# Kernel optimization log

Hardware: AMD Instinct MI355X
Metric: run time of the kernel (lower is better)

The kernel has to match this reference:

```python
"""Hybrid diffusion / flow-matching trunk: one inference step serving two request groups with shared weights.

Layer i uses token mixer (i mod 3): 0 = differential attention, 1 = bidirectional RWKV-7 time mixing,
2 = windowed grouped-query attention with a per-head sink logit. Every layer is followed by a dense
squared-ReLU MLP. Every sub-layer: pre-RMSNorm, adaLN shift/scale from SiLU(cond) @ ada_w, gated residual.
Context tokens use cond = c_ctx and read only context tokens; latent tokens use cond = c and read
all cached context tokens plus latent tokens (2-D axial rotary on latent q/k only).

Inputs:
  x_prompt   (BATCH, SEQ, D_MODEL)          context tokens of new requests (group i)
  x_sample   (DEC_BATCH, DEC_SEQ, D_MODEL)  noisy latent tokens on a GRID_W-wide grid (group ii)
  cache_da_k / cache_da_v (DEC_BATCH, N_LAYERS_DA, PAST_LEN, DA_HEADS, 2*DA_HEAD_DIM)
  state_rwkv (DEC_BATCH, N_LAYERS_RWKV, 2, RWKV_HEADS, RWKV_HEAD, RWKV_HEAD)   [fwd, bwd] final context states
  cache_swa_k / cache_swa_v (DEC_BATCH, N_LAYERS_SWA, PAST_LEN, SWA_KV_HEADS, SWA_HEAD_DIM)
  c (DEC_BATCH, D_MODEL) conditioning vectors; c_ctx (D_MODEL,) learned context conditioning; weights.
Outputs (tuple):
  y_prompt (BATCH, SEQ, D_MODEL), y_sample (DEC_BATCH, DEC_SEQ, D_MODEL),
  new_da_k, new_da_v (BATCH, N_LAYERS_DA, SEQ, DA_HEADS, 2*DA_HEAD_DIM),
  new_state_rwkv (BATCH, N_LAYERS_RWKV, 2, RWKV_HEADS, RWKV_HEAD, RWKV_HEAD),
  new_swa_k, new_swa_v (BATCH, N_LAYERS_SWA, SEQ, SWA_KV_HEADS, SWA_HEAD_DIM).
"""
import math
import jax, jax.numpy as jnp
from jax import lax

D_MODEL = 1024
BATCH = 32
SEQ = 256
DEPTH = 4
DEC_BATCH = 2
DEC_SEQ = 2048
PAST_LEN = 256

GRID_W = 64
N_MIXERS = 3
N_LAYERS_DA = (DEPTH + 2) // 3
N_LAYERS_RWKV = (DEPTH + 1) // 3
N_LAYERS_SWA = DEPTH // 3
Q_BLOCK = 128
ROPE_BASE = 10000.0
NORM_EPS = 1e-6
D_FF = 4 * D_MODEL
NEG_INF = -1e30
DA_HEAD_DIM = 64
DA_HEADS = D_MODEL // (2 * DA_HEAD_DIM)
RWKV_HEAD = 64
RWKV_HEADS = D_MODEL // RWKV_HEAD
RWKV_DECAY_LORA = 64
RWKV_ICLR_LORA = 64
RWKV_GATE_LORA = 128
RWKV_GN_EPS = 64e-5
SWA_HEAD_DIM = 64
SWA_HEADS = D_MODEL // SWA_HEAD_DIM
SWA_KV_HEADS = SWA_HEADS // 4
SWA_GROUP = SWA_HEADS // SWA_KV_HEADS
WINDOW = 128


f32 = jnp.float32


def rms_norm(x, gain=None):
    xf = x.astype(f32)
    y = xf * lax.rsqrt(jnp.mean(xf * xf, axis=-1, keepdims=True) + NORM_EPS)
    if gain is not None:
        y = y * gain.astype(f32)
    return y.astype(x.dtype)


def modulation(cond, ada_w, ada_b):
    m = jax.nn.silu(cond) @ ada_w + ada_b
    return jnp.split(m[:, None, :], 6, axis=-1)


def adaln(x, shift, scale):
    return rms_norm(x) * (1 + scale) + shift


def squared_relu_mlp(h, w1, w2):
    return jnp.square(jax.nn.relu(h @ w1)) @ w2


def axial_rope(n_tok, head_dim):
    n_rows = n_tok // GRID_W
    rows = jnp.broadcast_to(jnp.arange(n_rows, dtype=f32)[:, None], (n_rows, GRID_W)).reshape(-1)
    cols = jnp.broadcast_to(jnp.arange(GRID_W, dtype=f32)[None, :], (n_rows, GRID_W)).reshape(-1)
    n_freq = head_dim // 4
    inv = ROPE_BASE ** (-jnp.arange(n_freq, dtype=f32) / n_freq)
    ang = jnp.concatenate([rows[:, None] * inv, cols[:, None] * inv], axis=-1)
    return jnp.cos(ang), jnp.sin(ang)


def apply_rope(x, cos, sin):
    shape = (cos.shape[0],) + (1,) * (x.ndim - 3) + (cos.shape[1],)
    cos = cos.reshape(shape)
    sin = sin.reshape(shape)
    x1, x2 = jnp.split(x.astype(f32), 2, axis=-1)
    return jnp.concatenate([x1 * cos - x2 * sin, x2 * cos + x1 * sin], axis=-1).astype(x.dtype)


def map_query_blocks(fn, q):
    b, t = q.shape[:2]
    nb = t // Q_BLOCK
    qb = jnp.moveaxis(q.reshape(b, nb, Q_BLOCK, *q.shape[2:]), 1, 0)
    out = jnp.moveaxis(lax.map(fn, qb), 0, 1)
    return out.reshape(b, t, *out.shape[3:])


def da_project(h, p):
    b, t, _ = h.shape
    q, k, v = jnp.split(h @ p['wqkv'], 3, axis=-1)
    q = rms_norm(q.reshape(b, t, DA_HEADS, 2, DA_HEAD_DIM), p['q_norm'])
    k = rms_norm(k.reshape(b, t, DA_HEADS, 2, DA_HEAD_DIM), p['k_norm'])
    v = v.reshape(b, t, DA_HEADS, 2 * DA_HEAD_DIM)
    return q, k, v


def da_lambda_value(lam, lam_init):
    lp = lam.astype(f32)
    return jnp.exp(jnp.sum(lp[0] * lp[1])) - jnp.exp(jnp.sum(lp[2] * lp[3])) + lam_init


def diff_attention(q, k, v, lam):
    scale = DA_HEAD_DIM ** -0.5

    def block(qb):
        s = jnp.einsum('bqhmd,bshmd->bhmqs', qb, k).astype(f32) * scale
        pr = jax.nn.softmax(s, axis=-1)
        pr = pr[:, :, 0] - lam * pr[:, :, 1]
        return jnp.einsum('bhqs,bshe->bqhe', pr, v).astype(v.dtype)

    return map_query_blocks(block, q)


def da_output(o, p, lam_init):
    b, t = o.shape[:2]
    o = rms_norm(o, p['subln']) * (1.0 - lam_init)
    return o.reshape(b, t, -1) @ p['wo']


def da_context(h, p, lam_init):
    b, t, _ = h.shape
    q, k, v = da_project(h, p)
    lam = da_lambda_value(p['lam'], lam_init)
    o = diff_attention(q, k, v, lam)
    return da_output(o, p, lam_init), k.reshape(b, t, DA_HEADS, 2 * DA_HEAD_DIM), v


def da_latent(h, ctx_k, ctx_v, cos, sin, p, lam_init):
    b = h.shape[0]
    q, k, v = da_project(h, p)
    q = apply_rope(q, cos, sin)
    k = apply_rope(k, cos, sin)
    n_ctx = ctx_k.shape[1]
    keys = jnp.concatenate([ctx_k.reshape(b, n_ctx, DA_HEADS, 2, DA_HEAD_DIM).astype(k.dtype), k], axis=1)
    vals = jnp.concatenate([ctx_v.astype(v.dtype), v], axis=1)
    lam = da_lambda_value(p['lam'], lam_init)
    o = diff_attention(q, keys, vals, lam)
    return da_output(o, p, lam_init)


def swa_project(h, p):
    b, t, _ = h.shape
    nq = SWA_HEADS * SWA_HEAD_DIM
    nk = SWA_KV_HEADS * SWA_HEAD_DIM
    q, k, v = jnp.split(h @ p['wqkv'], [nq, nq + nk], axis=-1)
    q = rms_norm(q.reshape(b, t, SWA_KV_HEADS, SWA_GROUP, SWA_HEAD_DIM), p['q_norm'])
    k = rms_norm(k.reshape(b, t, SWA_KV_HEADS, SWA_HEAD_DIM), p['k_norm'])
    v = v.reshape(b, t, SWA_KV_HEADS, SWA_HEAD_DIM)
    return q, k, v


def swa_context(h, p):
    b, t, _ = h.shape
    q, k, v = swa_project(h, p)
    scale = SWA_HEAD_DIM ** -0.5
    sink = p['sink'].astype(f32).reshape(SWA_KV_HEADS, SWA_GROUP)

    def block(qb):
        s = jnp.einsum('bqjgd,bsjd->bjgqs', qb, k).astype(f32) * scale
        sk = jnp.broadcast_to(sink[None, :, :, None, None], s.shape[:-1] + (1,))
        pr = jax.nn.softmax(jnp.concatenate([s, sk], axis=-1), axis=-1)[..., :-1]
        return jnp.einsum('bjgqs,bsjd->bqjgd', pr, v).astype(v.dtype)

    o = map_query_blocks(block, q)
    return o.reshape(b, t, -1) @ p['wo'], k, v


def swa_latent(h, ctx_k, ctx_v, cos, sin, p):
    b, t, _ = h.shape
    q, k, v = swa_project(h, p)
    q = apply_rope(q, cos, sin)
    k = apply_rope(k, cos, sin)
    scale = SWA_HEAD_DIM ** -0.5
    nb = t // WINDOW
    qb = q.reshape(b, nb, WINDOW, SWA_KV_HEADS, SWA_GROUP, SWA_HEAD_DIM)
    pad = ((0, 0), (WINDOW, WINDOW), (0, 0), (0, 0))
    kp = jnp.pad(k, pad).reshape(b, nb + 2, WINDOW, SWA_KV_HEADS, SWA_HEAD_DIM)
    vp = jnp.pad(v, pad).reshape(b, nb + 2, WINDOW, SWA_KV_HEADS, SWA_HEAD_DIM)
    kband = jnp.concatenate([kp[:, :-2], kp[:, 1:-1], kp[:, 2:]], axis=2)
    vband = jnp.concatenate([vp[:, :-2], vp[:, 1:-1], vp[:, 2:]], axis=2)
    s_loc = jnp.einsum('bnqjgd,bnsjd->bnjgqs', qb, kband).astype(f32) * scale
    qi = jnp.arange(WINDOW)[:, None]
    si = jnp.arange(3 * WINDOW)[None, :]
    rel = si - qi
    in_window = (rel >= 0) & (rel <= 2 * WINDOW)
    key_pos = (jnp.arange(nb)[:, None, None] - 1) * WINDOW + si[None]
    valid = in_window[None] & (key_pos >= 0) & (key_pos < t)
    s_loc = jnp.where(valid[None, :, None, None], s_loc, NEG_INF)
    s_ctx = jnp.einsum('bnqjgd,bljd->bnjgql', qb, ctx_k.astype(q.dtype)).astype(f32) * scale
    sink = p['sink'].astype(f32).reshape(SWA_KV_HEADS, SWA_GROUP)
    sk = jnp.broadcast_to(sink[None, None, :, :, None, None], s_loc.shape[:-1] + (1,))
    n_ctx = ctx_k.shape[1]
    pr = jax.nn.softmax(jnp.concatenate([s_ctx, s_loc, sk], axis=-1), axis=-1)
    o = (jnp.einsum('bnjgql,bljd->bnqjgd', pr[..., :n_ctx], ctx_v.astype(f32))
         + jnp.einsum('bnjgqs,bnsjd->bnqjgd', pr[..., n_ctx:n_ctx + 3 * WINDOW], vband))
    return o.reshape(b, t, -1).astype(h.dtype) @ p['wo']


def token_shift_delta(x):
    xp = jnp.pad(x, ((0, 0), (1, 1), (0, 0)))
    return 0.5 * (xp[:, :-2] + xp[:, 2:]) - x


def wkv_scan(s0, r, w, k, v, a, bb, reverse):
    seq = tuple(jnp.moveaxis(z.astype(f32), 1, 0) for z in (r, w, k, v, a, bb))

    def step(s, inp):
        rt, wt, kt, vt, at, bt = inp
        sa = jnp.einsum('bhvk,bhk->bhv', s, at)
        s = s * wt[:, :, None, :] + sa[..., None] * bt[:, :, None, :] + vt[..., None] * kt[:, :, None, :]
        return s, jnp.einsum('bhvk,bhk->bhv', s, rt)

    s_fin, ys = lax.scan(step, s0.astype(f32), seq, reverse=reverse)
    return s_fin, jnp.moveaxis(ys, 0, 1)


def rwkv_mixer(h, s0, p):
    b, t, d = h.shape
    heads = lambda z: z.reshape(*z.shape[:-1], RWKV_HEADS, RWKV_HEAD)
    xx = token_shift_delta(h)
    xs = h[None] + xx[None] * p['mu'][:, None, None, :]
    r, k, v = jnp.einsum('mbtd,mde->mbte', xs[:3], p['wrkv'])
    xw, xa, xg = xs[3], xs[4], xs[5]
    w_lora = jnp.einsum('zbtr,zrd->zbtd', jnp.tanh(jnp.einsum('btd,zdr->zbtr', xw, p['w1'])), p['w2'])
    w_log = -jax.nn.softplus(-(p['w0'][:, None, None, :] + w_lora).astype(f32)) - 0.5
    decay = jnp.exp(-jnp.exp(w_log))
    a_lora = jnp.einsum('zbtr,zrd->zbtd', jnp.einsum('btd,zdr->zbtr', xa, p['a1']), p['a2'])
    a = jax.nn.sigmoid((p['a0'][:, None, None, :] + a_lora).astype(f32))
    g = jax.nn.sigmoid(xg @ p['g1']) @ p['g2']
    kk = heads((k * p['k_k']).astype(f32))
    kk = kk * lax.rsqrt(jnp.maximum(jnp.sum(kk * kk, axis=-1, keepdims=True), 1e-24))
    kd = heads(k.astype(f32)[None] * (1 + (a - 1) * p['k_a'].astype(f32)))
    b_vec = kk[None] * heads(a)
    r_h = heads(r.astype(f32))
    v_h = heads(v.astype(f32))
    s_f, y_f = wkv_scan(s0[:, 0], r_h, heads(decay[0]), kd[0], v_h, -kk, b_vec[0], False)
    s_b, y_b = wkv_scan(s0[:, 1], r_h, heads(decay[1]), kd[1], v_h, -kk, b_vec[1], True)
    y = y_f + y_b
    mu = jnp.mean(y, axis=-1, keepdims=True)
    var = jnp.mean(jnp.square(y - mu), axis=-1, keepdims=True)
    y = (y - mu) * lax.rsqrt(var + RWKV_GN_EPS) * heads(p['ln_w'].astype(f32)) + heads(p['ln_b'].astype(f32))
    bonus = jnp.sum(r_h[None] * kd * p['r_k'].astype(f32), axis=-1, keepdims=True).sum(axis=0) * v_h
    out = ((y + bonus).reshape(b, t, d).astype(h.dtype) * g) @ p['wo']
    return out, jnp.stack([s_f, s_b], axis=1).astype(h.dtype)


def setup_inputs(seed: int = 0) -> dict:
    key = jax.random.key(seed)
    ks = iter(jax.random.split(key, 64))
    D = D_MODEL

    def nrm(shape, scale):
        return scale * jax.random.normal(next(ks), shape, f32)

    def uni(shape, lo, hi):
        return jax.random.uniform(next(ks), shape, f32, lo, hi)

    nq = SWA_HEADS * SWA_HEAD_DIM
    return {
        'x_prompt': nrm((BATCH, SEQ, D), 1.0),
        'x_sample': nrm((DEC_BATCH, DEC_SEQ, D), 1.0),
        'cache_da_k': nrm((DEC_BATCH, N_LAYERS_DA, PAST_LEN, DA_HEADS, 2 * DA_HEAD_DIM), 1.0),
        'cache_da_v': nrm((DEC_BATCH, N_LAYERS_DA, PAST_LEN, DA_HEADS, 2 * DA_HEAD_DIM), 1.0),
        'state_rwkv': nrm((DEC_BATCH, N_LAYERS_RWKV, 2, RWKV_HEADS, RWKV_HEAD, RWKV_HEAD), 1.0),
        'cache_swa_k': nrm((DEC_BATCH, N_LAYERS_SWA, PAST_LEN, SWA_KV_HEADS, SWA_HEAD_DIM), 1.0),
        'cache_swa_v': nrm((DEC_BATCH, N_LAYERS_SWA, PAST_LEN, SWA_KV_HEADS, SWA_HEAD_DIM), 1.0),
        'c': nrm((DEC_BATCH, D), 1.0),
        'c_ctx': nrm((D,), 1.0),
        'ada_w': nrm((DEPTH, D, 6 * D), 0.5 * D ** -0.5),
        'ada_b': nrm((DEPTH, 6 * D), 0.02),
        'mlp_w1': nrm((DEPTH, D, D_FF), D ** -0.5),
        'mlp_w2': nrm((DEPTH, D_FF, D), D_FF ** -0.5),
        'da_wqkv': nrm((N_LAYERS_DA, D, 3 * D), D ** -0.5),
        'da_q_norm': 1.0 + nrm((N_LAYERS_DA, DA_HEAD_DIM), 0.02),
        'da_k_norm': 1.0 + nrm((N_LAYERS_DA, DA_HEAD_DIM), 0.02),
        'da_lambda': nrm((N_LAYERS_DA, 4, DA_HEAD_DIM), 0.1),
        'da_subln': 1.0 + nrm((N_LAYERS_DA, 2 * DA_HEAD_DIM), 0.02),
        'da_wo': nrm((N_LAYERS_DA, D, D), D ** -0.5),
        'rwkv_mu': uni((N_LAYERS_RWKV, 6, D), 0.0, 1.0),
        'rwkv_wrkv': nrm((N_LAYERS_RWKV, 3, D, D), D ** -0.5),
        'rwkv_w0': uni((N_LAYERS_RWKV, 2, D), -6.0, 1.0),
        'rwkv_w1': nrm((N_LAYERS_RWKV, 2, D, RWKV_DECAY_LORA), D ** -0.5),
        'rwkv_w2': nrm((N_LAYERS_RWKV, 2, RWKV_DECAY_LORA, D), 0.5 * RWKV_DECAY_LORA ** -0.5),
        'rwkv_a0': nrm((N_LAYERS_RWKV, 2, D), 0.1),
        'rwkv_a1': nrm((N_LAYERS_RWKV, 2, D, RWKV_ICLR_LORA), D ** -0.5),
        'rwkv_a2': nrm((N_LAYERS_RWKV, 2, RWKV_ICLR_LORA, D), 0.5 * RWKV_ICLR_LORA ** -0.5),
        'rwkv_g1': nrm((N_LAYERS_RWKV, D, RWKV_GATE_LORA), D ** -0.5),
        'rwkv_g2': nrm((N_LAYERS_RWKV, RWKV_GATE_LORA, D), RWKV_GATE_LORA ** -0.5),
        'rwkv_k_k': 0.85 + nrm((N_LAYERS_RWKV, D), 0.02),
        'rwkv_k_a': 1.0 + nrm((N_LAYERS_RWKV, D), 0.02),
        'rwkv_r_k': nrm((N_LAYERS_RWKV, RWKV_HEADS, RWKV_HEAD), 0.1),
        'rwkv_ln_w': 1.0 + nrm((N_LAYERS_RWKV, D), 0.02),
        'rwkv_ln_b': nrm((N_LAYERS_RWKV, D), 0.02),
        'rwkv_wo': nrm((N_LAYERS_RWKV, D, D), D ** -0.5),
        'swa_wqkv': nrm((N_LAYERS_SWA, D, nq + 2 * SWA_KV_HEADS * SWA_HEAD_DIM), D ** -0.5),
        'swa_q_norm': 1.0 + nrm((N_LAYERS_SWA, SWA_HEAD_DIM), 0.02),
        'swa_k_norm': 1.0 + nrm((N_LAYERS_SWA, SWA_HEAD_DIM), 0.02),
        'swa_sink': nrm((N_LAYERS_SWA, SWA_HEADS), 0.5),
        'swa_wo': nrm((N_LAYERS_SWA, nq, D), nq ** -0.5),
    }


def reference(x_prompt, x_sample, cache_da_k, cache_da_v, state_rwkv, cache_swa_k, cache_swa_v, c,
              c_ctx, ada_w, ada_b, mlp_w1, mlp_w2,
              da_wqkv, da_q_norm, da_k_norm, da_lambda, da_subln, da_wo,
              rwkv_mu, rwkv_wrkv, rwkv_w0, rwkv_w1, rwkv_w2, rwkv_a0, rwkv_a1, rwkv_a2,
              rwkv_g1, rwkv_g2, rwkv_k_k, rwkv_k_a, rwkv_r_k, rwkv_ln_w, rwkv_ln_b, rwkv_wo,
              swa_wqkv, swa_q_norm, swa_k_norm, swa_sink, swa_wo):
    x_ctx = x_prompt
    x_lat = x_sample
    n_lat = x_sample.shape[1]
    cos_da, sin_da = axial_rope(n_lat, DA_HEAD_DIM)
    cos_swa, sin_swa = axial_rope(n_lat, SWA_HEAD_DIM)
    b_ctx = x_prompt.shape[0]
    da_k_list, da_v_list, rwkv_list, swa_k_list, swa_v_list = [], [], [], [], []
    for i in range(DEPTH):
        kind = i % N_MIXERS
        j = i // N_MIXERS
        sh_m_c, sc_m_c, g_m_c, sh_f_c, sc_f_c, g_f_c = modulation(c_ctx[None, :], ada_w[i], ada_b[i])
        sh_m_l, sc_m_l, g_m_l, sh_f_l, sc_f_l, g_f_l = modulation(c, ada_w[i], ada_b[i])
        h_ctx = adaln(x_ctx, sh_m_c, sc_m_c)
        h_lat = adaln(x_lat, sh_m_l, sc_m_l)
        if kind == 0:
            p = {'wqkv': da_wqkv[j], 'q_norm': da_q_norm[j], 'k_norm': da_k_norm[j],
                 'lam': da_lambda[j], 'subln': da_subln[j], 'wo': da_wo[j]}
            lam_init = 0.8 - 0.6 * math.exp(-0.3 * i)
            o_ctx, k_new, v_new = da_context(h_ctx, p, lam_init)
            o_lat = da_latent(h_lat, cache_da_k[:, j], cache_da_v[:, j], cos_da, sin_da, p, lam_init)
            da_k_list.append(k_new)
            da_v_list.append(v_new)
        elif kind == 1:
            p = {'mu': rwkv_mu[j], 'wrkv': rwkv_wrkv[j], 'w0': rwkv_w0[j], 'w1': rwkv_w1[j],
                 'w2': rwkv_w2[j], 'a0': rwkv_a0[j], 'a1': rwkv_a1[j], 'a2': rwkv_a2[j],
                 'g1': rwkv_g1[j], 'g2': rwkv_g2[j], 'k_k': rwkv_k_k[j], 'k_a': rwkv_k_a[j],
                 'r_k': rwkv_r_k[j], 'ln_w': rwkv_ln_w[j], 'ln_b': rwkv_ln_b[j], 'wo': rwkv_wo[j]}
            s_zero = jnp.zeros((b_ctx, 2, RWKV_HEADS, RWKV_HEAD, RWKV_HEAD), f32)
            o_ctx, s_new = rwkv_mixer(h_ctx, s_zero, p)
            o_lat, _ = rwkv_mixer(h_lat, state_rwkv[:, j], p)
            rwkv_list.append(s_new)
        else:
            p = {'wqkv': swa_wqkv[j], 'q_norm': swa_q_norm[j], 'k_norm': swa_k_norm[j],
                 'sink': swa_sink[j], 'wo': swa_wo[j]}
            o_ctx, k_new, v_new = swa_context(h_ctx, p)
            o_lat = swa_latent(h_lat, cache_swa_k[:, j], cache_swa_v[:, j], cos_swa, sin_swa, p)
            swa_k_list.append(k_new)
            swa_v_list.append(v_new)
        x_ctx = x_ctx + g_m_c * o_ctx
        x_lat = x_lat + g_m_l * o_lat
        x_ctx = x_ctx + g_f_c * squared_relu_mlp(adaln(x_ctx, sh_f_c, sc_f_c), mlp_w1[i], mlp_w2[i])
        x_lat = x_lat + g_f_l * squared_relu_mlp(adaln(x_lat, sh_f_l, sc_f_l), mlp_w1[i], mlp_w2[i])
    new_da_k = jnp.stack(da_k_list, axis=1)
    new_da_v = jnp.stack(da_v_list, axis=1)
    new_state_rwkv = jnp.stack(rwkv_list, axis=1)
    new_swa_k = jnp.stack(swa_k_list, axis=1)
    new_swa_v = jnp.stack(swa_v_list, axis=1)
    return (x_ctx, x_lat, new_da_k, new_da_v, new_state_rwkv, new_swa_k, new_swa_v)
```

## Files before the change

### kernel.hip

```cpp
#include <hip/hip_runtime.h>
#include <hip/hip_cooperative_groups.h>
#include <cstdio>
#include <cstdint>
namespace cg = cooperative_groups;
#define DI __device__ __forceinline__
namespace pg8 {
#define PG8_LAS __attribute__((address_space(3)))
typedef unsigned short bf16_t;
typedef short bf16x8 __attribute__((ext_vector_type(8)));
typedef float f32x4 __attribute__((ext_vector_type(4)));
typedef unsigned u32x4 __attribute__((ext_vector_type(4)));
constexpr int BM = 256, BK = 64, HALF = 128, HTB = HALF * BK * 2  , STAGE_BYTES = 8 * HTB, NXCD = 8, WGM = 8;

__host__ __device__ __forceinline__ int lds_byte(int r, int c) { const int st = (r >> 4) * 2 + (c >> 5), rr = r & 15, cc = c & 31, ob = rr * 64 + cc * 2; return st * 1024 + (ob ^ (((ob >> 9) & 1) << 5)); }
__host__ __device__ __forceinline__ void stage_rc(int b, int& R, int& C) { const int st = b / 1024, sb = b % 1024, swz = sb ^ (((sb >> 9) & 1) << 5); R = (st >> 1) * 16 + swz / 64; C = (st & 1) * 32 + (swz % 64) / 2; }
__host__ __device__ __forceinline__ int perm32(int rho) { const int n = rho >> 4, i = rho & 15; return 8 * (i >> 2) + 4 * n + (i & 3); }

struct Unit { int pm, pn; };
struct Gemm { const bf16_t* A; const bf16_t* Bt; int lda, ldb, M, N, K; };

struct StaticOrder {
    int nM, nN, nwg, G, c;
    __host__ __device__ void init(int M, int N, int G_, int c_) { nM = M / BM; nN = N / BM; nwg = nM * nN; G = G_; c = c_; }
    __host__ __device__ bool next(int i, Unit& u) const {
        const long L = (long)i * G + c; if (L >= nwg) return false;
        int wgid = (int)L; { const int q = nwg / NXCD, r = nwg % NXCD, xcd = wgid % NXCD, off = wgid / NXCD; wgid = (xcd < r ? xcd * (q + 1) : r * (q + 1) + (xcd - r) * q) + off; }
        const int nig = WGM * nN, gid = wgid / nig, fm = gid * WGM, gsz = (nM - fm) < WGM ? (nM - fm) : WGM;
        u.pm = fm + ((wgid % nig) % gsz); u.pn = (wgid % nig) / gsz; return true;
    }
    __device__ __forceinline__ void a_ready(const Unit&) const {}
    __device__ __forceinline__ void done(const Unit&) const {}
};


template <class Epi, class Sched, bool ALIGN_EPI = false, bool SP2 = false>
__device__ __forceinline__ void gemm_phase(PG8_LAS unsigned char* lds, const Gemm g, const Sched& S, const Epi& E, const int tid) {
    const int wid = __builtin_amdgcn_readfirstlane(tid >> 6), lane = tid & 63, wr = wid >> 2, wc = wid & 3, fr = lane & 15, fq = lane >> 4;
    const int K = g.K, nt = K / BK;
    unsigned voffA[2], voffB[2];
#pragma unroll
    for (int i = 0; i < 2; ++i) { int R, C; stage_rc(tid * 16 + i * 8192, R, C); const int Rb = Epi::PERM ? ((R & ~31) + perm32(R & 31)) : R;
        voffA[i] = (unsigned)(R * g.lda + C) * 2u; voffB[i] = (unsigned)(Rb * g.ldb + C) * 2u; }
    const size_t kstep = (size_t)(BK * 2);
    const size_t hstepA = (size_t)HALF * g.lda * 2, hstepB = (size_t)HALF * g.ldb * 2;
    const size_t tstepA = 2 * hstepA, tstepB = 2 * hstepB;
    const unsigned ldsw = (unsigned)wid * 1024u;
    const int aoff = lds_byte(wr * 64 + fr, fq * 8), boff = lds_byte(wc * 32 + fr, fq * 8);
#define PG8_SA(b, h) (((b) * 2 + (h)) * HTB)
#define PG8_SB(b, h) ((4 + (b) * 2 + (h)) * HTB)
#define PG8_STAGE(bufoff, gbase, voff) do { _Pragma("unroll") for (int _i = 0; _i < 2; ++_i) \
        __builtin_amdgcn_global_load_lds((const unsigned*)((const char*)(gbase) + (voff)[_i]), (PG8_LAS unsigned*)(lds + (bufoff) + ldsw + _i * 8192), 16, 0, 0); } while (0)
#define PG8_LDA(dst, b, h) do { _Pragma("unroll") for (int m = 0; m < 4; ++m) _Pragma("unroll") for (int k = 0; k < 2; ++k) dst[m][k] = *(const PG8_LAS bf16x8*)(lds + PG8_SA(b, h) + aoff + m * 2048 + k * 1024); } while (0)
#define PG8_LDB(dst, b, h) do { _Pragma("unroll") for (int n = 0; n < 2; ++n) _Pragma("unroll") for (int k = 0; k < 2; ++k) dst[n][k] = *(const PG8_LAS bf16x8*)(lds + PG8_SB(b, h) + boff + n * 2048 + k * 1024); } while (0)
#define PG8_MMA(ai, bj, At, Bt) do { __builtin_amdgcn_s_setprio(1); _Pragma("unroll") for (int m = 0; m < 4; ++m) _Pragma("unroll") for (int n = 0; n < 2; ++n) _Pragma("unroll") for (int k = 0; k < 2; ++k) \
        acc[ai][bj][m][n] = __builtin_amdgcn_mfma_f32_16x16x32_bf16(Bt[n][k], At[m][k], acc[ai][bj][m][n], 0, 0, 0); __builtin_amdgcn_s_setprio(0); } while (0)
#define PG8_WAIT_V(n) asm volatile("s_waitcnt vmcnt(" #n ")" ::: "memory")
#define PG8_WAIT_L(n) asm volatile("s_waitcnt lgkmcnt(" #n ")" ::: "memory")
#define PG8_BAR __builtin_amdgcn_s_barrier()
#define PG8_SCHED __builtin_amdgcn_sched_barrier(0)
    Unit cur, nxt; int ui = 0;
    if (!S.next(0, cur)) return;
    f32x4 acc[2][2][4][2];
#pragma unroll
    for (int a = 0; a < 2; ++a)
#pragma unroll
        for (int b = 0; b < 2; ++b)
#pragma unroll
            for (int m = 0; m < 4; ++m)
#pragma unroll
                for (int n = 0; n < 2; ++n) acc[a][b][m][n] = (f32x4){0.f, 0.f, 0.f, 0.f};
    bf16x8 At[4][2], B0[2][2], B1[2][2];
    const char* cA = (const char*)g.A + (size_t)cur.pm * tstepA; const char* cB = (const char*)g.Bt + (size_t)cur.pn * tstepB;
    S.a_ready(cur);
    if constexpr (SP2) {
        PG8_STAGE(PG8_SB(0, 0), cB, voffB); PG8_STAGE(PG8_SB(0, 1), cB + hstepB, voffB); PG8_STAGE(PG8_SA(0, 0), cA, voffA); PG8_STAGE(PG8_SA(0, 1), cA + hstepA, voffA);
        if (wr == 1) PG8_BAR;
        PG8_WAIT_V(2); PG8_BAR;
        PG8_STAGE(PG8_SB(1, 0), cB + kstep, voffB); PG8_STAGE(PG8_SA(1, 0), cA + kstep, voffA); PG8_STAGE(PG8_SB(1, 1), cB + hstepB + kstep, voffB);
        PG8_WAIT_V(6); PG8_BAR;
    } else {
        PG8_STAGE(PG8_SB(0, 0), cB, voffB); PG8_STAGE(PG8_SA(0, 0), cA, voffA); PG8_STAGE(PG8_SB(0, 1), cB + hstepB, voffB); PG8_STAGE(PG8_SA(0, 1), cA + hstepA, voffA);
        if (wr == 1) PG8_BAR;
        PG8_WAIT_V(4); PG8_BAR;
        PG8_STAGE(PG8_SB(1, 0), cB + kstep, voffB); PG8_STAGE(PG8_SA(1, 0), cA + kstep, voffA); PG8_STAGE(PG8_SB(1, 1), cB + hstepB + kstep, voffB);
        PG8_WAIT_V(6); PG8_BAR;
    }
    for (;;) {
        const bool has_next = S.next(ui + 1, nxt);
        const char* nA = has_next ? (const char*)g.A + (size_t)nxt.pm * tstepA : cA; const char* nB = has_next ? (const char*)g.Bt + (size_t)nxt.pn * tstepB : cB;
        for (int t = 0; t < nt; t += 2) {
            const bool last = (t == nt - 2);
            const char* a1 = cA + (size_t)(t + 1) * kstep;
            const char* a2 = last ? nA : cA + (size_t)(t + 2) * kstep; const char* b2 = last ? nB : cB + (size_t)(t + 2) * kstep;
            const char* a3 = a2 + kstep; const char* b3 = b2 + kstep;
            if (last && has_next) S.a_ready(nxt);
            if constexpr (SP2) {
            PG8_LDB(B0, 0, 0); PG8_LDB(B1, 0, 1); PG8_SCHED; PG8_LDA(At, 0, 0); PG8_STAGE(PG8_SA(1, 1), a1 + hstepA, voffA);
            PG8_WAIT_V(8); PG8_WAIT_L(0); PG8_BAR; PG8_MMA(0, 0, At, B0); PG8_MMA(0, 1, At, B1); PG8_BAR; PG8_SCHED;
            PG8_LDA(At, 0, 1); PG8_STAGE(PG8_SB(0, 0), b2, voffB); PG8_STAGE(PG8_SB(0, 1), b2 + hstepB, voffB); PG8_STAGE(PG8_SA(0, 0), a2, voffA);
            PG8_WAIT_V(8); PG8_WAIT_L(0); PG8_BAR; PG8_MMA(1, 0, At, B0); PG8_MMA(1, 1, At, B1); PG8_BAR; PG8_SCHED;
            PG8_LDB(B0, 1, 0); PG8_LDB(B1, 1, 1); PG8_SCHED; PG8_LDA(At, 1, 0); PG8_STAGE(PG8_SA(0, 1), a2 + hstepA, voffA);
            PG8_WAIT_V(8); PG8_WAIT_L(0); PG8_BAR; PG8_MMA(0, 0, At, B0); PG8_MMA(0, 1, At, B1); PG8_BAR; PG8_SCHED;
            PG8_LDA(At, 1, 1); PG8_STAGE(PG8_SB(1, 0), b3, voffB); PG8_STAGE(PG8_SB(1, 1), b3 + hstepB, voffB); PG8_STAGE(PG8_SA(1, 0), a3, voffA);
            PG8_WAIT_V(8); PG8_WAIT_L(0); PG8_BAR; PG8_MMA(1, 0, At, B0); PG8_MMA(1, 1, At, B1); PG8_BAR; PG8_SCHED;
            } else {
            PG8_LDB(B0, 0, 0); PG8_SCHED; PG8_LDA(At, 0, 0); PG8_STAGE(PG8_SA(1, 1), a1 + hstepA, voffA);
            PG8_WAIT_L(8); PG8_BAR; PG8_WAIT_L(0); PG8_MMA(0, 0, At, B0); PG8_BAR; PG8_SCHED;
            PG8_LDB(B1, 0, 1); PG8_STAGE(PG8_SB(0, 0), b2, voffB);
            PG8_BAR; PG8_WAIT_L(0); PG8_MMA(0, 1, At, B1); PG8_BAR;
            PG8_LDA(At, 0, 1); PG8_STAGE(PG8_SA(0, 0), a2, voffA);
            PG8_BAR; PG8_WAIT_L(0); PG8_MMA(1, 0, At, B0); PG8_BAR; PG8_SCHED;
            PG8_STAGE(PG8_SB(0, 1), b2 + hstepB, voffB);
            PG8_WAIT_V(6); PG8_BAR; PG8_MMA(1, 1, At, B1); PG8_BAR;
            PG8_LDB(B0, 1, 0); PG8_SCHED; PG8_LDA(At, 1, 0); PG8_STAGE(PG8_SA(0, 1), a2 + hstepA, voffA);
            PG8_WAIT_L(8); PG8_BAR; PG8_WAIT_L(0); PG8_MMA(0, 0, At, B0); PG8_BAR; PG8_SCHED;
            PG8_LDB(B1, 1, 1); PG8_STAGE(PG8_SB(1, 0), b3, voffB);
            PG8_BAR; PG8_WAIT_L(0); PG8_MMA(0, 1, At, B1); PG8_BAR;
            PG8_LDA(At, 1, 1); PG8_STAGE(PG8_SA(1, 0), a3, voffA);
            PG8_BAR; PG8_WAIT_L(0); PG8_MMA(1, 0, At, B0); PG8_BAR; PG8_SCHED;
            PG8_STAGE(PG8_SB(1, 1), b3 + hstepB, voffB);
            PG8_WAIT_V(6); PG8_BAR; PG8_MMA(1, 1, At, B1); PG8_BAR;
            }
        }
        if constexpr (ALIGN_EPI) { if (wr == 0) PG8_BAR; }
        if constexpr (!Epi::AFTER_DRAIN) { E(acc, cur, wr, wc, fr, fq); S.done(cur); }
        if (!has_next) break;
#pragma unroll
        for (int a = 0; a < 2; ++a)
#pragma unroll
            for (int b = 0; b < 2; ++b)
#pragma unroll
                for (int m = 0; m < 4; ++m)
#pragma unroll
                    for (int n = 0; n < 2; ++n) acc[a][b][m][n] = (f32x4){0.f, 0.f, 0.f, 0.f};
        cur = nxt; cA = nA; cB = nB; ++ui;
        if constexpr (ALIGN_EPI) { if (wr == 1) PG8_BAR; }
    }
    PG8_WAIT_V(0);
    if constexpr (!ALIGN_EPI) { if (wr == 0) PG8_BAR; }
    PG8_BAR;
    if constexpr (Epi::AFTER_DRAIN) { E.fused(acc, cur, wr, wc, fr, fq, lds, wid, lane); S.done(cur); }
#undef PG8_SA
#undef PG8_SB
#undef PG8_STAGE
#undef PG8_LDA
#undef PG8_LDB
#undef PG8_MMA
#undef PG8_WAIT_V
#undef PG8_WAIT_L
#undef PG8_BAR
#undef PG8_SCHED
}
}


#define LAS __attribute__((address_space(3)))
typedef unsigned short bf16_t;
typedef short bf16x8 __attribute__((ext_vector_type(8)));
typedef float f32x4 __attribute__((ext_vector_type(4)));
typedef float f32x2 __attribute__((ext_vector_type(2)));
typedef float f32x16 __attribute__((ext_vector_type(16)));
typedef unsigned u32x4 __attribute__((ext_vector_type(4)));
typedef unsigned u32x2 __attribute__((ext_vector_type(2)));
typedef __bf16 bf16x2_t __attribute__((ext_vector_type(2)));

constexpr int D = 1024, FFD = 4096, M_CTX = 8192, M_LAT = 4096, M_ALL = 12288, T_CTX = 256, T_LAT = 2048, NPAST = 256;
constexpr int MODW = 6144;
constexpr size_t MiB = 1u << 20;
constexpr size_t O_X = 0, O_DAK = 12582912, O_DAV = 29360128, O_RW = 46137344, O_SWK = 50331648, O_SWV = 52428800;
constexpr size_t WS_MOD = 0;
constexpr size_t WS_BAR = 400 * 1024;
constexpr size_t WS_ROPE = 512 * 1024;
constexpr size_t WS_SEGF = 1 * MiB;
constexpr size_t WS_W = 33 * MiB;
constexpr size_t WS_A = 53 * MiB;
constexpr size_t WS_B = 101 * MiB;
constexpr size_t WS_C = 197 * MiB;
constexpr size_t WS_END = 341 * MiB;
constexpr size_t WS_W1T = WS_A + 24 * MiB, WS_W2T = WS_A + 32 * MiB;
constexpr size_t WS_QKV = WS_B, WS_AO = WS_B + 72 * MiB;
constexpr size_t WS_LORA = WS_B + 72 * MiB;
constexpr size_t WS_RG = WS_A, WS_RAO = WS_A + 24 * MiB, WS_TS = WS_A + 24 * MiB;
constexpr size_t WS_E = WS_C, WS_AA = WS_C + 48 * MiB, WS_Y = WS_C + 96 * MiB;
constexpr size_t WS_VTC = WS_C, WS_VTL = WS_C + 32 * MiB, WS_KC = WS_C + 48 * MiB;
constexpr size_t WS_S1T = WS_W;
constexpr size_t WS_S2T = WS_W + 14 * MiB;
constexpr size_t WS_G2T = WS_W + 16 * MiB;
constexpr size_t WS_RWO = WS_W + 17 * MiB;
constexpr size_t WS_WQKVT = WS_W, WS_WOT = WS_W + 8 * MiB;

constexpr float LOG2E = 1.4426950408889634f;
constexpr float QSCALE = 0.125f * LOG2E;

struct Params { const float* in[40]; float* out; unsigned char* ws; int ph_lo, ph_hi; };
typedef const __attribute__((address_space(4))) Params* KP;

DI unsigned cvtpk(float lo, float hi) { f32x2 v = {lo, hi}; bf16x2_t b = __builtin_convertvector(v, bf16x2_t); return __builtin_bit_cast(unsigned, b); }
DI float bflo(unsigned w) { return __uint_as_float(w << 16); }
DI float bfhi(unsigned w) { return __uint_as_float(w & 0xffff0000u); }
DI float bf2f(bf16_t b) { return __uint_as_float(((unsigned)b) << 16); }
DI void unpack8(const u32x4 w, float (&f)[8]) { f[0] = bflo(w.x); f[1] = bfhi(w.x); f[2] = bflo(w.y); f[3] = bfhi(w.y); f[4] = bflo(w.z); f[5] = bfhi(w.z); f[6] = bflo(w.w); f[7] = bfhi(w.w); }
DI u32x4 pack8(const float (&f)[8]) { u32x4 w; w.x = cvtpk(f[0], f[1]); w.y = cvtpk(f[2], f[3]); w.z = cvtpk(f[4], f[5]); w.w = cvtpk(f[6], f[7]); return w; }
template <int CTRL> DI float dpp_mov(float v) { return __uint_as_float((unsigned)__builtin_amdgcn_update_dpp(0, (int)__float_as_uint(v), CTRL, 0xF, 0xF, true)); }
DI float sum2(float v) { v += dpp_mov<0xB1>(v); return v; }
DI float sum8(float v) { v += dpp_mov<0xB1>(v); v += dpp_mov<0x4E>(v); v += dpp_mov<0x141>(v); return v; }
DI float wave_sum(float v) {
#pragma unroll
    for (int o = 1; o < 64; o <<= 1) v += __shfl_xor(v, o);
    return v;
}
DI float sigmoidf_(float x) { return 1.f / (1.f + __expf(-x)); }
DI int cond_of_row(int row) { return row < M_CTX ? 0 : (row < M_CTX + T_LAT ? 1 : 2); }

struct EpiAct {
    static constexpr bool PERM = true, AFTER_DRAIN = false;
    bf16_t* O; int ldc; int mode; bf16_t* O2; int ldc2; const float* b0; const float* b1;
    DI void operator()(const pg8::f32x4 (&acc)[2][2][4][2], const pg8::Unit& u, int wr, int wc, int fr, int fq) const {
        const int row0 = u.pm * 256 + wr * 64 + fr;
        bf16_t* base = O; int ld = ldc; int colt = u.pn * 256; int act0 = 0, act1 = 0; const float* bias = nullptr; float cmul = 1.f;
        if (mode == 1) { act0 = act1 = 1; }
        else if (mode == 2) { if (u.pn >= 12) { base = O2; ld = ldc2; colt = (u.pn - 12) * 256; act0 = (u.pn == 12) ? 2 : 3; act1 = 0; } }
        else if (mode == 3) { act0 = act1 = 4; if (u.pn < 8) { bias = b0 + u.pn * 256; cmul = 0.6065306597126334f; base = O + (size_t)(u.pn >> 2) * M_ALL * D; colt = (u.pn & 3) * 256; }
                              else { bias = b1 + (u.pn - 8) * 256; base = O2 + (size_t)((u.pn - 8) >> 2) * M_ALL * D; colt = (u.pn & 3) * 256; ld = ldc2; } }
        const int cw = wc * 32 + 8 * fq;
#pragma unroll
        for (int ai = 0; ai < 2; ++ai)
#pragma unroll
            for (int m = 0; m < 4; ++m) {
                bf16_t* rowp = base + (size_t)(row0 + ai * 128 + m * 16) * ld + colt + cw;
#pragma unroll
                for (int bj = 0; bj < 2; ++bj) {
                    const int act = bj ? act1 : act0;
                    float v[8];
#pragma unroll
                    for (int j = 0; j < 4; ++j) { v[j] = acc[ai][bj][m][0][j]; v[4 + j] = acc[ai][bj][m][1][j]; }
                    if (act == 1) {
#pragma unroll
                        for (int j = 0; j < 8; ++j) { const float r = fmaxf(v[j], 0.f); v[j] = r * r; }
                    } else if (act == 2) {
#pragma unroll
                        for (int j = 0; j < 8; ++j) { const float e2 = __expf(2.f * v[j]); v[j] = 1.f - 2.f / (e2 + 1.f); }
                    } else if (act == 3) {
#pragma unroll
                        for (int j = 0; j < 8; ++j) v[j] = sigmoidf_(v[j]);
                    } else if (act == 4) {
                        const float* bp = bias + bj * 128 + cw;
#pragma unroll
                        for (int j = 0; j < 8; ++j) v[j] = cmul * sigmoidf_(v[j] + bp[j]);
                    }
                    *(u32x4*)(rowp + bj * 128) = pack8(v);
                }
            }
    }
};
struct EpiRes {
    static constexpr bool PERM = false, AFTER_DRAIN = false;
    float* X; const float* gate3;
    DI void operator()(const pg8::f32x4 (&acc)[2][2][4][2], const pg8::Unit& u, int wr, int wc, int fr, int fq) const {
        const int cond = u.pm < 32 ? 0 : (u.pm < 40 ? 1 : 2);
        const float* g = gate3 + cond * MODW;
        const int col0 = u.pn * 256 + wc * 32 + 4 * fq, row0 = u.pm * 256 + wr * 64 + fr;
#pragma unroll
        for (int bj = 0; bj < 2; ++bj)
#pragma unroll
            for (int n = 0; n < 2; ++n) {
                const int col = col0 + bj * 128 + n * 16;
                const f32x4 gv = *(const f32x4*)(g + col);
#pragma unroll
                for (int ai = 0; ai < 2; ++ai)
#pragma unroll
                    for (int m = 0; m < 4; ++m) {
                        float* p = X + (size_t)(row0 + ai * 128 + m * 16) * D + col;
                        f32x4 v = *(const f32x4*)p; v += gv * acc[ai][bj][m][n]; *(f32x4*)p = v;
                    }
            }
    }
};

template <class Epi> DI void run_gemm(LAS unsigned char* lds, const bf16_t* A, int lda, const bf16_t* Bt, int ldb, int N, int K, const Epi& E, int tid) {
    pg8::Gemm g{A, Bt, lda, ldb, M_ALL, N, K}; pg8::StaticOrder S; S.init(M_ALL, N, (int)gridDim.x, (int)blockIdx.x);
    pg8::gemm_phase<Epi, pg8::StaticOrder, true, true>(lds, g, S, E, tid);
}

DI void titem(const float* W, int N, bf16_t* dst, int ldt, int nrow0, int kcol0, const float* ks, int kb, int nb, LAS float* scr, int lane) {
    const int k0 = 64 * kb, n0 = 32 * nb;
    const int c = lane & 7;
    if (W) {
#pragma unroll 8
        for (int i = 0; i < 32; ++i) { const int kk = 2 * i + (lane >> 5); float w = W[(size_t)(k0 + kk) * N + n0 + (lane & 31)]; if (ks) w *= ks[k0 + kk]; scr[kk * 33 + (lane & 31)] = w; }
        asm volatile("s_waitcnt lgkmcnt(0)" ::: "memory");
#pragma unroll
        for (int j = 0; j < 4; ++j) { const int n = (lane >> 3) + 8 * j; const LAS float* s = scr + (8 * c) * 33 + n;
            u32x4 o; o.x = cvtpk(s[0 * 33], s[1 * 33]); o.y = cvtpk(s[2 * 33], s[3 * 33]); o.z = cvtpk(s[4 * 33], s[5 * 33]); o.w = cvtpk(s[6 * 33], s[7 * 33]);
            *(u32x4*)(dst + (size_t)(nrow0 + n0 + n) * ldt + kcol0 + k0 + 8 * c) = o; }
        asm volatile("s_waitcnt lgkmcnt(0)" ::: "memory");
    } else {
#pragma unroll
        for (int j = 0; j < 4; ++j) { const int n = (lane >> 3) + 8 * j; *(u32x4*)(dst + (size_t)(nrow0 + n0 + n) * ldt + kcol0 + k0 + 8 * c) = (u32x4){0u, 0u, 0u, 0u}; }
    }
}
struct WaveCtx { int gw, ngw, lane; LAS float* scr; };
DI void tmat(const WaveCtx& w, int& itbase, const float* W, int K, int N, bf16_t* dst, int ldt, int nrow0, int kcol0, const float* ks) {
    const int nblk = N / 32, nit = (K / 64) * nblk;
    int first = (w.gw - itbase % w.ngw + w.ngw) % w.ngw;
    for (int it = first; it < nit; it += w.ngw) titem(W, N, dst, ldt, nrow0, kcol0, ks, it / nblk, it % nblk, w.scr, w.lane);
    itbase += nit;
}
DI void tzero(const WaveCtx& w, int& itbase, int K, int N, bf16_t* dst, int ldt, int nrow0, int kcol0) {
    const int nblk = N / 32, nit = (K / 64) * nblk;
    int first = (w.gw - itbase % w.ngw + w.ngw) % w.ngw;
    for (int it = first; it < nit; it += w.ngw) titem(nullptr, N, dst, ldt, nrow0, kcol0, nullptr, it / nblk, it % nblk, w.scr, w.lane);
    itbase += nit;
}

DI void convert_mixer_weights(KP p, const WaveCtx& w, int layer) {
    const int kind = layer % 3, j = layer / 3; unsigned char* ws = p->ws; int ib = 0;
    if (kind == 0) {
        tmat(w, ib, p->in[13] + (size_t)j * D * 3072, D, 3072, (bf16_t*)(ws + WS_WQKVT), D, 0, 0, nullptr);
        tmat(w, ib, p->in[18] + (size_t)j * D * D, D, D, (bf16_t*)(ws + WS_WOT), D, 0, 0, nullptr);
    } else if (kind == 2) {
        tmat(w, ib, p->in[35], D, 1536, (bf16_t*)(ws + WS_WQKVT), D, 0, 0, nullptr);
        tmat(w, ib, p->in[39], D, D, (bf16_t*)(ws + WS_WOT), D, 0, 0, nullptr);
    } else {
        bf16_t* s1 = (bf16_t*)(ws + WS_S1T); const float* mu = p->in[19];
        for (int m = 0; m < 3; ++m) {
            tmat(w, ib, p->in[20] + (size_t)m * D * D, D, D, s1, 2048, m * 1024, 0, nullptr);
            tmat(w, ib, p->in[20] + (size_t)m * D * D, D, D, s1, 2048, m * 1024, 1024, mu + m * D);
        }
        for (int d = 0; d < 2; ++d) {
            tmat(w, ib, p->in[22] + (size_t)d * D * 64, D, 64, s1, 2048, 3072 + d * 64, 0, nullptr);
            tmat(w, ib, p->in[22] + (size_t)d * D * 64, D, 64, s1, 2048, 3072 + d * 64, 1024, mu + 3 * D);
            tmat(w, ib, p->in[25] + (size_t)d * D * 64, D, 64, s1, 2048, 3200 + d * 64, 0, nullptr);
            tmat(w, ib, p->in[25] + (size_t)d * D * 64, D, 64, s1, 2048, 3200 + d * 64, 1024, mu + 4 * D);
        }
        tmat(w, ib, p->in[27], D, 128, s1, 2048, 3328, 0, nullptr);
        tmat(w, ib, p->in[27], D, 128, s1, 2048, 3328, 1024, mu + 5 * D);
        tzero(w, ib, 2048, 128, s1, 2048, 3456, 0);
        bf16_t* s2 = (bf16_t*)(ws + WS_S2T);
        for (int rg = 0; rg < 4; ++rg)
            for (int kb = 0; kb < 4; ++kb) {
                if (kb == rg) tmat(w, ib, (rg < 2 ? p->in[23] : p->in[26]) + (size_t)(rg & 1) * 64 * D, 64, D, s2, 256, rg * 1024, kb * 64, nullptr);
                else tzero(w, ib, 64, D, s2, 256, rg * 1024, kb * 64);
            }
        bf16_t* g2 = (bf16_t*)(ws + WS_G2T);
        tmat(w, ib, p->in[28], 128, D, g2, 256, 0, 0, nullptr);
        tzero(w, ib, 128, D, g2, 256, 0, 128);
        tmat(w, ib, p->in[34], D, D, (bf16_t*)(ws + WS_RWO), D, 0, 0, nullptr);
    }
}
DI void convert_mlp_weights(KP p, const WaveCtx& w, int layer) {
    int ib = 0;
    tmat(w, ib, p->in[11] + (size_t)layer * D * FFD, D, FFD, (bf16_t*)(p->ws + WS_W1T), D, 0, 0, nullptr);
    tmat(w, ib, p->in[12] + (size_t)layer * D * FFD, FFD, D, (bf16_t*)(p->ws + WS_W2T), FFD, 0, 0, nullptr);
}

DI void phase_mod(KP p, LAS unsigned char* lds, const int tid) {
    LAS float* sl = (LAS float*)lds;
    LAS float* red = sl + 3 * 1024;
    for (int i = tid; i < 3 * 1024; i += 512) { const int c = i >> 10, k = i & 1023; const float v = (c == 0) ? p->in[8][k] : p->in[7][(c - 1) * 1024 + k]; sl[i] = v / (1.f + __expf(-v)); }
    __syncthreads();
    float* mod = (float*)(p->ws + WS_MOD);
    const int cg_ = tid & 63, kg = tid >> 6;
    for (int unit = blockIdx.x; unit < 4 * 96; unit += gridDim.x) {
        const int l = unit / 96, c0 = (unit % 96) * 64;
        const float* W = p->in[9] + (size_t)l * D * MODW + c0 + cg_;
        float a0 = 0.f, a1 = 0.f, a2 = 0.f;
#pragma unroll 8
        for (int k = kg * 128; k < kg * 128 + 128; ++k) { const float wv = W[(size_t)k * MODW]; a0 += sl[k] * wv; a1 += sl[1024 + k] * wv; a2 += sl[2048 + k] * wv; }
        red[(kg * 3 + 0) * 64 + cg_] = a0; red[(kg * 3 + 1) * 64 + cg_] = a1; red[(kg * 3 + 2) * 64 + cg_] = a2;
        __syncthreads();
        if (tid < 192) { const int c = tid >> 6; float s = p->in[10][l * MODW + c0 + cg_];
#pragma unroll
            for (int q = 0; q < 8; ++q) s += red[(q * 3 + c) * 64 + cg_];
            mod[(size_t)(l * 3 + c) * MODW + c0 + cg_] = s; }
        __syncthreads();
    }
    float* rc = (float*)(p->ws + WS_ROPE); float* rs = rc + 2048 * 32;
    for (int i = blockIdx.x * 512 + tid; i < 2048 * 32; i += gridDim.x * 512) {
        const int t = i >> 5, jj = i & 31; const int pos = (jj < 16) ? (t >> 6) : (t & 63); const int f = jj & 15;
        const float inv = __builtin_amdgcn_exp2f(-(float)f * (13.287712379549449f / 16.f)); const float ang = (float)pos * inv;
        const float kq = rintf(ang * 0.15915494309189535f); float rr = fmaf(-kq, 6.2831855f, ang); rr = fmaf(-kq, -1.7484555e-7f, rr);
        rc[i] = __cosf(rr); rs[i] = __sinf(rr);
    }
}

DI void norm_row(const float* xr, const float* sc, const float* sh, int lane, f32x4 (&h)[4], bool valid) {
    const f32x4* x4 = (const f32x4*)xr + lane; float ss = 0.f;
#pragma unroll
    for (int j = 0; j < 4; ++j) { h[j] = valid ? x4[64 * j] : (f32x4){0.f, 0.f, 0.f, 0.f}; ss += (h[j].x * h[j].x + h[j].y * h[j].y) + (h[j].z * h[j].z + h[j].w * h[j].w); }
    const float rstd = rsqrtf(wave_sum(ss) * (1.f / D) + 1e-6f);
    const f32x4* sc4 = (const f32x4*)sc + lane; const f32x4* sh4 = (const f32x4*)sh + lane;
#pragma unroll
    for (int j = 0; j < 4; ++j) { const f32x4 s = sc4[64 * j], b = sh4[64 * j]; h[j] = valid ? (h[j] * rstd * (1.f + s) + b) : (f32x4){0.f, 0.f, 0.f, 0.f}; }
}
DI const float* xrow_ptr(KP p, int row, bool from_input) {
    if (from_input) return row < M_CTX ? p->in[0] + (size_t)row * D : p->in[1] + (size_t)(row - M_CTX) * D;
    return p->out + O_X + (size_t)row * D;
}
DI void phase_norm(KP p, const WaveCtx& w, int layer, int which) {
    const float* mod = (const float*)(p->ws + WS_MOD) + (size_t)layer * 3 * MODW;
    bf16_t* H = (bf16_t*)(p->ws + WS_A);
    const bool from_in = (layer == 0 && which == 0);
    for (int row = w.gw; row < M_ALL; row += w.ngw) {
        const float* mc = mod + cond_of_row(row) * MODW + which * 3 * D;
        const float* xr = xrow_ptr(p, row, from_in);
        f32x4 h[4];
        if (from_in) { const f32x4* x4 = (const f32x4*)xr + w.lane; f32x4* o4 = (f32x4*)(p->out + O_X + (size_t)row * D) + w.lane;
#pragma unroll
            for (int j = 0; j < 4; ++j) o4[64 * j] = x4[64 * j]; }
        norm_row(xr, mc + D, mc, w.lane, h, true);
        u32x2* o = (u32x2*)(H + (size_t)row * D) + w.lane;
#pragma unroll
        for (int j = 0; j < 4; ++j) { u32x2 v; v.x = cvtpk(h[j].x, h[j].y); v.y = cvtpk(h[j].z, h[j].w); o[64 * j] = v; }
    }
}
DI void phase_norm_rwkv(KP p, const WaveCtx& w, int layer) {
    const float* mod = (const float*)(p->ws + WS_MOD) + (size_t)layer * 3 * MODW;
    bf16_t* A2 = (bf16_t*)(p->ws + WS_A);
    for (int row = w.gw; row < M_ALL; row += w.ngw) {
        const float* mc = mod + cond_of_row(row) * MODW;
        int t, T; if (row < M_CTX) { t = row & 255; T = T_CTX; } else { t = (row - M_CTX) & 2047; T = T_LAT; }
        const float* xr = p->out + O_X + (size_t)row * D;
        f32x4 hc[4], hp[4], hn[4];
        norm_row(xr, mc + D, mc, w.lane, hc, true);
        norm_row(xr - D, mc + D, mc, w.lane, hp, t > 0);
        norm_row(t < T - 1 ? xr + D : xr, mc + D, mc, w.lane, hn, t < T - 1);
        u32x2* o = (u32x2*)(A2 + (size_t)row * 2048) + w.lane;
#pragma unroll
        for (int j = 0; j < 4; ++j) {
            u32x2 v; v.x = cvtpk(hc[j].x, hc[j].y); v.y = cvtpk(hc[j].z, hc[j].w); o[64 * j] = v;
            const f32x4 xx = 0.5f * (hp[j] + hn[j]) - hc[j];
            u32x2 q; q.x = cvtpk(xx.x, xx.y); q.y = cvtpk(xx.z, xx.w); o[256 + 64 * j] = q;
        }
    }
}

struct AttnCfg {
    int ldq;
    int nq, nk;
    int vw;
    int dv, nvh;
    int kl, j;
    const float *qn, *kn;
    float *kout, *vout;
    const float *ck, *cv;
};
DI AttnCfg make_cfg(KP p, int kind, int j) {
    AttnCfg c;
    if (kind == 0) { c.ldq = 3072; c.nq = 16; c.nk = 16; c.vw = 1024; c.dv = 128; c.nvh = 8; c.kl = 2; c.j = j; c.qn = p->in[14] + j * 64; c.kn = p->in[15] + j * 64;
        c.kout = p->out + O_DAK; c.vout = p->out + O_DAV; c.ck = p->in[2]; c.cv = p->in[3]; }
    else { c.ldq = 1536; c.nq = 16; c.nk = 4; c.vw = 256; c.dv = 64; c.nvh = 4; c.kl = 1; c.j = 0; c.qn = p->in[36]; c.kn = p->in[37];
        c.kout = p->out + O_SWK; c.vout = p->out + O_SWV; c.ck = p->in[5]; c.cv = p->in[6]; }
    return c;
}

DI void phase_qkprep(KP p, const WaveCtx& w, const AttnCfg& c, LAS unsigned char* lds_wave) {
    bf16_t* QKV = (bf16_t*)(p->ws + WS_QKV);
    const float* rc = (const float*)(p->ws + WS_ROPE); const float* rs = rc + 2048 * 32;
    const int lane = w.lane, g = lane >> 1, half = lane & 1;
    const int ng = c.nq + c.nk;
    for (int row = w.gw; row < M_ALL; row += w.ngw) {
        const bool lat = row >= M_CTX; const int tl = lat ? ((row - M_CTX) & 2047) : 0;
        const int b = row >> 8, t = row & 255;
        if (g < ng) {
            const bool isq = g < c.nq;
            const int col = (isq ? g * 64 : 1024 + (g - c.nq) * 64) + half * 32;
            bf16_t* src = QKV + (size_t)row * c.ldq + col;
            float v[32]; float ss = 0.f;
#pragma unroll
            for (int q4 = 0; q4 < 4; ++q4) { const u32x4 wv = *(const u32x4*)(src + 8 * q4); float f[8]; unpack8(wv, f);
#pragma unroll
                for (int e = 0; e < 8; ++e) { v[8 * q4 + e] = f[e]; ss += f[e] * f[e]; } }
            ss = sum2(ss);
            const float rstd = rsqrtf(ss * (1.f / 64.f) + 1e-6f);
            const float* gn = (isq ? c.qn : c.kn) + half * 32;
#pragma unroll
            for (int e = 0; e < 32; ++e) v[e] = v[e] * rstd * gn[e];
            if (lat) {
                const float* cp = rc + tl * 32; const float* sp = rs + tl * 32;
#pragma unroll
                for (int e = 0; e < 32; ++e) { const float pr = dpp_mov<0xB1>(v[e]); const float cs = cp[e], sn = sp[e]; v[e] = half ? (v[e] * cs + pr * sn) : (v[e] * cs - pr * sn); }
            }
            if (!isq && !lat) {
                float* ko = c.kout + ((size_t)(b * c.kl + c.j) * 256 + t) * (c.nk * 64) + (g - c.nq) * 64 + half * 32;
#pragma unroll
                for (int q4 = 0; q4 < 8; ++q4) *(f32x4*)(ko + 4 * q4) = (f32x4){v[4 * q4], v[4 * q4 + 1], v[4 * q4 + 2], v[4 * q4 + 3]};
            }
            const float qs = isq ? QSCALE : 1.f;
#pragma unroll
            for (int q4 = 0; q4 < 4; ++q4) { float f[8];
#pragma unroll
                for (int e = 0; e < 8; ++e) f[e] = v[8 * q4 + e] * qs;
                *(u32x4*)(src + 8 * q4) = pack8(f); }
        }
        if (!lat) {
            const bf16_t* vs = QKV + (size_t)row * c.ldq + 1024 + c.nk * 64;
            float* vo = c.vout + ((size_t)(b * c.kl + c.j) * 256 + t) * c.vw;
            for (int i = lane * 4; i < c.vw; i += 256) { const u32x2 wv = *(const u32x2*)(vs + i); *(f32x4*)(vo + i) = (f32x4){bflo(wv.x), bfhi(wv.x), bflo(wv.y), bfhi(wv.y)}; }
        }
    }
    {
        const int kw = c.nk * 64; bf16_t* Kc = (bf16_t*)(p->ws + WS_KC);
        const int n8 = 2 * 256 * kw / 8;
        for (int i = w.gw * 64 + lane; i < n8; i += w.ngw * 64) {
            const int r = (i * 8) / kw, cc = (i * 8) % kw; const int b = r >> 8, t = r & 255;
            const float* s = c.ck + ((size_t)(b * c.kl + c.j) * 256 + t) * kw + cc;
            const f32x4 a = *(const f32x4*)s, bq = *(const f32x4*)(s + 4);
            u32x4 o; o.x = cvtpk(a.x, a.y); o.y = cvtpk(a.z, a.w); o.z = cvtpk(bq.x, bq.y); o.w = cvtpk(bq.z, bq.w);
            *(u32x4*)(Kc + (size_t)r * kw + cc) = o;
        }
    }
    {
        LAS bf16_t* T = (LAS bf16_t*)lds_wave; const int pitch = c.dv + 2;
        bf16_t* VtC = (bf16_t*)(p->ws + WS_VTC); bf16_t* VtL = (bf16_t*)(p->ws + WS_VTL);
        const int n_ctx = 32 * 8 * c.nvh, n_lat = 2 * 64 * c.nvh, n_cache = 2 * 8 * c.nvh, ntile = n_ctx + n_lat + n_cache;
        const int cpr = c.dv / 8;
        for (int tile = w.gw; tile < ntile; tile += w.ngw) {
            int vh, blk, seq, kindt; int r = tile;
            if (r < n_ctx) { kindt = 0; vh = r % c.nvh; r /= c.nvh; blk = r % 8; seq = r / 8; }
            else if (r < n_ctx + n_lat) { r -= n_ctx; kindt = 1; vh = r % c.nvh; r /= c.nvh; blk = r % 64; seq = r / 64; }
            else { r -= n_ctx + n_lat; kindt = 2; vh = r % c.nvh; r /= c.nvh; blk = r % 8; seq = r / 8; }
            for (int ch = lane; ch < 32 * cpr; ch += 64) {
                const int tr = ch / cpr, cc = (ch % cpr) * 8; u32x4 wv;
                if (kindt == 2) { const float* s = c.cv + ((size_t)(seq * c.kl + c.j) * 256 + blk * 32 + tr) * c.vw + vh * c.dv + cc;
                    const f32x4 a = *(const f32x4*)s, bq = *(const f32x4*)(s + 4); wv.x = cvtpk(a.x, a.y); wv.y = cvtpk(a.z, a.w); wv.z = cvtpk(bq.x, bq.y); wv.w = cvtpk(bq.z, bq.w); }
                else { const int row = (kindt == 0 ? seq * 256 : M_CTX + seq * 2048) + blk * 32 + tr;
                    wv = *(const u32x4*)(QKV + (size_t)row * c.ldq + 1024 + c.nk * 64 + vh * c.dv + cc); }
                LAS unsigned* d = (LAS unsigned*)(T + tr * pitch + cc);
                d[0] = wv.x; d[1] = wv.y; d[2] = wv.z; d[3] = wv.w;
            }
            asm volatile("s_waitcnt lgkmcnt(0)" ::: "memory");
            bf16_t* dst; int ldv;
            if (kindt == 0) { dst = VtC + (size_t)((seq * c.nvh + vh) * c.dv) * 256 + blk * 32; ldv = 256; }
            else { dst = VtL + (size_t)((seq * c.nvh + vh) * c.dv) * 2304 + (kindt == 1 ? 256 : 0) + blk * 32; ldv = 2304; }
            for (int id = lane; id < c.dv * 4; id += 64) {
                const int d = id >> 2, cch = id & 3, sl = cch >> 1, hi = cch & 1;
                unsigned short e[8];
#pragma unroll
                for (int q = 0; q < 8; ++q) { const int kv = 16 * sl + 8 * (q >> 2) + 4 * hi + (q & 3); e[q] = T[kv * pitch + d]; }
                u32x4 o; o.x = e[0] | ((unsigned)e[1] << 16); o.y = e[2] | ((unsigned)e[3] << 16); o.z = e[4] | ((unsigned)e[5] << 16); o.w = e[6] | ((unsigned)e[7] << 16);
                *(u32x4*)(dst + (size_t)d * ldv + cch * 8) = o;
            }
            asm volatile("s_waitcnt lgkmcnt(0)" ::: "memory");
        }
    }
}

#define MFMA32(a, b, c) __builtin_amdgcn_mfma_f32_32x32x16_bf16((a), (b), (c), 0, 0, 0)
DI int crow(int r, int hi) { return (r & 3) + 8 * (r >> 2) + 4 * hi; }

template <int NDT, bool MASK>
DI void attn_seg(f32x16 (&o)[NDT], float& m, float& l, const bf16x8 (&qr)[4], const bf16_t* K, int ldk, const bf16_t* Vt, int ldv, int ntiles, int r32, int hi, int qpos, int kpos0) {
    for (int t = 0; t < ntiles; ++t) {
        const bf16_t* kp = K + (size_t)(t * 32 + r32) * ldk + 8 * hi;
        bf16x8 kf[4];
#pragma unroll
        for (int d0 = 0; d0 < 4; ++d0) kf[d0] = *(const bf16x8*)(kp + 16 * d0);
        f32x16 pr;
#pragma unroll
        for (int r = 0; r < 16; ++r) pr[r] = 0.f;
#pragma unroll
        for (int d0 = 0; d0 < 4; ++d0) pr = MFMA32(kf[d0], qr[d0], pr);
        if (MASK) {
#pragma unroll
            for (int r = 0; r < 16; ++r) { const int dl = kpos0 + t * 32 + crow(r, hi) - qpos; if (dl > 128 || dl < -128) pr[r] = -1e30f; }
        }
        float mx = pr[0];
#pragma unroll
        for (int r = 1; r < 16; ++r) mx = fmaxf(mx, pr[r]);
        mx = fmaxf(mx, __shfl_xor(mx, 32));
        const float mn = fmaxf(m, mx);
        const float alpha = __builtin_amdgcn_exp2f(m - mn);
        m = mn;
        float rsum = 0.f;
#pragma unroll
        for (int r = 0; r < 16; ++r) { pr[r] = __builtin_amdgcn_exp2f(pr[r] - mn); rsum += pr[r]; }
        l = l * alpha + rsum;
#pragma unroll
        for (int dt = 0; dt < NDT; ++dt)
#pragma unroll
            for (int r = 0; r < 16; ++r) o[dt][r] *= alpha;
        bf16x8 pb[2];
#pragma unroll
        for (int s = 0; s < 2; ++s) { u32x4 wv; wv.x = cvtpk(pr[8 * s], pr[8 * s + 1]); wv.y = cvtpk(pr[8 * s + 2], pr[8 * s + 3]); wv.z = cvtpk(pr[8 * s + 4], pr[8 * s + 5]); wv.w = cvtpk(pr[8 * s + 6], pr[8 * s + 7]); pb[s] = __builtin_bit_cast(bf16x8, wv); }
#pragma unroll
        for (int dt = 0; dt < NDT; ++dt) {
            const bf16_t* vp = Vt + (size_t)(dt * 32 + r32) * ldv + t * 32 + hi * 8;
            const bf16x8 v0 = *(const bf16x8*)(vp), v1 = *(const bf16x8*)(vp + 16);
            o[dt] = MFMA32(v0, pb[0], o[dt]); o[dt] = MFMA32(v1, pb[1], o[dt]);
        }
    }
}
DI void load_q(bf16x8 (&qr)[4], const bf16_t* Q, int ldq, int r32, int hi) {
#pragma unroll
    for (int d0 = 0; d0 < 4; ++d0) qr[d0] = *(const bf16x8*)(Q + (size_t)r32 * ldq + 16 * d0 + 8 * hi);
}
template <int NDT> DI void zero_o(f32x16 (&o)[NDT]) {
#pragma unroll
    for (int dt = 0; dt < NDT; ++dt)
#pragma unroll
        for (int r = 0; r < 16; ++r) o[dt][r] = 0.f;
}

DI void da_unit(KP p, int layer, bool is_lat, int b, int h, int qb, int lane, float lam, float lam_init, LAS float* osm) {
    const int j = layer / 3;
    const bf16_t* QKV = (const bf16_t*)(p->ws + WS_QKV); const bf16_t* Kc = (const bf16_t*)(p->ws + WS_KC);
    const bf16_t* VtC = (const bf16_t*)(p->ws + WS_VTC); const bf16_t* VtL = (const bf16_t*)(p->ws + WS_VTL);
    bf16_t* AO = (bf16_t*)(p->ws + WS_AO);
    const int r32 = lane & 31, hi = lane >> 5;
    const int row0 = (is_lat ? M_CTX + b * 2048 : b * 256) + qb * 32;
    const int seq0 = is_lat ? M_CTX + b * 2048 : b * 256;
    f32x16 o2[4];
    for (int mp = 0; mp < 2; ++mp) {
        bf16x8 qr[4]; load_q(qr, QKV + (size_t)row0 * 3072 + h * 128 + mp * 64, 3072, r32, hi);
        float m = -1e30f, l = 0.f; zero_o<4>(o2);
        if (is_lat) {
            const bf16_t* vt = VtL + (size_t)((b * 8 + h) * 128) * 2304;
            attn_seg<4, false>(o2, m, l, qr, Kc + (size_t)(b * 256) * 1024 + h * 128 + mp * 64, 1024, vt, 2304, 8, r32, hi, 0, 0);
            attn_seg<4, false>(o2, m, l, qr, QKV + (size_t)seq0 * 3072 + 1024 + h * 128 + mp * 64, 3072, vt + 256, 2304, 64, r32, hi, 0, 0);
        } else {
            attn_seg<4, false>(o2, m, l, qr, QKV + (size_t)seq0 * 3072 + 1024 + h * 128 + mp * 64, 3072, VtC + (size_t)((b * 8 + h) * 128) * 256, 256, 8, r32, hi, 0, 0);
        }
        l += __shfl_xor(l, 32);
        const float il = 1.f / l;
        if (mp == 0) {
#pragma unroll
            for (int dt = 0; dt < 4; ++dt)
#pragma unroll
                for (int r = 0; r < 16; ++r) osm[(dt * 16 + r) * 64 + lane] = o2[dt][r] * il;
        } else {
#pragma unroll
            for (int dt = 0; dt < 4; ++dt)
#pragma unroll
                for (int r = 0; r < 16; ++r) o2[dt][r] = osm[(dt * 16 + r) * 64 + lane] - lam * o2[dt][r] * il;
        }
    }
    f32x16 (&o1)[4] = o2;
    float ss = 0.f;
#pragma unroll
    for (int dt = 0; dt < 4; ++dt)
#pragma unroll
        for (int r = 0; r < 16; ++r) ss += o1[dt][r] * o1[dt][r];
    ss += __shfl_xor(ss, 32);
    const float sc = rsqrtf(ss * (1.f / 128.f) + 1e-6f) * (1.f - lam_init);
    const float* sg = p->in[17] + j * 128;
    bf16_t* orow = AO + (size_t)(row0 + r32) * D + h * 128;
#pragma unroll
    for (int dt = 0; dt < 4; ++dt)
#pragma unroll
        for (int k4 = 0; k4 < 4; ++k4) {
            const int d = dt * 32 + 8 * k4 + 4 * hi; const f32x4 gq = *(const f32x4*)(sg + d);
            u32x2 wv; wv.x = cvtpk(o1[dt][4 * k4] * sc * gq.x, o1[dt][4 * k4 + 1] * sc * gq.y); wv.y = cvtpk(o1[dt][4 * k4 + 2] * sc * gq.z, o1[dt][4 * k4 + 3] * sc * gq.w);
            *(u32x2*)(orow + d) = wv;
        }
}
DI void phase_attn_da(KP p, int layer, int wave, int lane, LAS float* osm) {
    const int j = layer / 3;
    const float* lp = p->in[16] + j * 256;
    const float s1 = wave_sum(lp[lane] * lp[64 + lane]), s2 = wave_sum(lp[128 + lane] * lp[192 + lane]);
    const float lam_init = 0.8f - 0.6f * expf(-0.3f * (float)layer);
    const float lam = expf(s1) - expf(s2) + lam_init;
    const int G = gridDim.x;
    if (wave < 4) {
        for (int u = blockIdx.x * 4 + wave; u < 1024; u += G * 4) { const int qb = u & 63, bh = u >> 6; da_unit(p, layer, true, bh >> 3, bh & 7, qb, lane, lam, lam_init, osm); }
    } else {
        for (int u = blockIdx.x * 4 + (wave - 4); u < 2048; u += G * 4) {
            const int bh = u >> 3, qb = u & 7;
            da_unit(p, layer, false, bh >> 3, bh & 7, qb, lane, lam, lam_init, osm);
        }
    }
}

DI void swa_unit(KP p, bool is_lat, int b, int qh, int qb, int lane) {
    const bf16_t* QKV = (const bf16_t*)(p->ws + WS_QKV); const bf16_t* Kc = (const bf16_t*)(p->ws + WS_KC);
    const bf16_t* VtC = (const bf16_t*)(p->ws + WS_VTC); const bf16_t* VtL = (const bf16_t*)(p->ws + WS_VTL);
    bf16_t* AO = (bf16_t*)(p->ws + WS_AO);
    const int r32 = lane & 31, hi = lane >> 5, kvh = qh >> 2;
    const int seq0 = is_lat ? M_CTX + b * 2048 : b * 256;
    const int row0 = seq0 + qb * 32;
    bf16x8 qr[4]; load_q(qr, QKV + (size_t)row0 * 1536 + qh * 64, 1536, r32, hi);
    f32x16 o[2]; zero_o<2>(o); float m = -1e30f, l = 0.f;
    if (is_lat) {
        const bf16_t* vt = VtL + (size_t)((b * 4 + kvh) * 64) * 2304;
        attn_seg<2, false>(o, m, l, qr, Kc + (size_t)(b * 256) * 256 + kvh * 64, 256, vt, 2304, 8, r32, hi, 0, 0);
        const int q0 = qb * 32; int t0 = q0 - 128; if (t0 < 0) t0 = 0; int t1 = q0 + 160; if (t1 > 2048) t1 = 2048;
        attn_seg<2, true>(o, m, l, qr, QKV + (size_t)(seq0 + t0) * 1536 + 1024 + kvh * 64, 1536, vt + 256 + t0, 2304, (t1 - t0) >> 5, r32, hi, q0 + r32, t0);
    } else {
        attn_seg<2, false>(o, m, l, qr, QKV + (size_t)seq0 * 1536 + 1024 + kvh * 64, 1536, VtC + (size_t)((b * 4 + kvh) * 64) * 256, 256, 8, r32, hi, 0, 0);
    }
    l += __shfl_xor(l, 32);
    l += __builtin_amdgcn_exp2f(p->in[38][qh] * LOG2E - m);
    const float il = 1.f / l;
    bf16_t* orow = AO + (size_t)(row0 + r32) * D + qh * 64;
#pragma unroll
    for (int dt = 0; dt < 2; ++dt)
#pragma unroll
        for (int k4 = 0; k4 < 4; ++k4) {
            const int d = dt * 32 + 8 * k4 + 4 * hi;
            u32x2 wv; wv.x = cvtpk(o[dt][4 * k4] * il, o[dt][4 * k4 + 1] * il); wv.y = cvtpk(o[dt][4 * k4 + 2] * il, o[dt][4 * k4 + 3] * il);
            *(u32x2*)(orow + d) = wv;
        }
}
DI void phase_attn_swa(KP p, int wave, int lane) {
    const int G = gridDim.x;
    for (int u = blockIdx.x * 8 + wave; u < 2048; u += G * 8) { const int qb = u & 63, bq = u >> 6; swa_unit(p, true, bq >> 4, bq & 15, qb, lane); }
    for (int u = blockIdx.x * 8 + wave; u < 4096; u += G * 8) { const int qb = u & 7, bq = u >> 3; swa_unit(p, false, bq >> 4, bq & 15, qb, lane); }
}

struct ScanRun {
    int row0;
    int h, dir;
    int t_first;
    int nsteps;
    int kind;
    const float* init;
    int init_ident;
    bf16_t* yout;
    float* fin;
};
DI void scan_run(KP p, const ScanRun& R, LAS float* sm, int lane) {
    const bf16_t* RKV = (const bf16_t*)(p->ws + WS_B);
    const bf16_t* E = (const bf16_t*)(p->ws + WS_E) + (size_t)R.dir * M_ALL * D;
    const bf16_t* AA = (const bf16_t*)(p->ws + WS_AA) + (size_t)R.dir * M_ALL * D;
    const int rg = lane >> 3, ks = lane & 7;
    const int st = lane >> 3, cs = lane & 7;
    const int hc = R.h * 64 + cs * 8;
    float kkw[8], kaw[8];
#pragma unroll
    for (int e = 0; e < 8; ++e) { kkw[e] = p->in[29][hc + e]; kaw[e] = p->in[30][hc + e]; }
    f32x2 s[8][4];
#pragma unroll
    for (int i = 0; i < 8; ++i)
#pragma unroll
        for (int q = 0; q < 4; ++q) {
            f32x2 v = {0.f, 0.f};
            if (R.init) v = *(const f32x2*)(R.init + (8 * rg + i) * 64 + 8 * ks + 2 * q);
            else if (R.init_ident) { v.x = (8 * rg + i == 8 * ks + 2 * q) ? 1.f : 0.f; v.y = (8 * rg + i == 8 * ks + 2 * q + 1) ? 1.f : 0.f; }
            s[i][q] = v;
        }
    const int sgn = R.dir ? -1 : 1;
    const int nch = R.nsteps >> 3;
    u32x4 gr, gk, gv, ge, ga;
    auto issue = [&](int c) {
        const int t = R.t_first + sgn * (c * 8 + st);
        const size_t row = (size_t)(R.row0 + t);
        gr = *(const u32x4*)(RKV + row * 3072 + hc); gk = *(const u32x4*)(RKV + row * 3072 + 1024 + hc); gv = *(const u32x4*)(RKV + row * 3072 + 2048 + hc);
        ge = *(const u32x4*)(E + row * D + hc); ga = *(const u32x4*)(AA + row * D + hc);
    };
    issue(0);
    for (int c = 0; c < nch; ++c) {
        {
            float fr[8], fk[8], fv[8], fe[8], fa[8];
            unpack8(gr, fr); unpack8(gk, fk); unpack8(gv, fv); unpack8(ge, fe); unpack8(ga, fa);
            float ss = 0.f; float kk[8];
#pragma unroll
            for (int e = 0; e < 8; ++e) { kk[e] = fk[e] * kkw[e]; ss += kk[e] * kk[e]; }
            ss = sum8(ss);
            const float rn = rsqrtf(fmaxf(ss, 1e-24f));
            LAS float* d = sm + st * 384 + cs * 8;
            f32x4 o0, o1;
#pragma unroll
            for (int e = 0; e < 8; ++e) kk[e] *= rn;
            o0 = (f32x4){-kk[0], -kk[1], -kk[2], -kk[3]}; o1 = (f32x4){-kk[4], -kk[5], -kk[6], -kk[7]}; *(LAS f32x4*)(d) = o0; *(LAS f32x4*)(d + 4) = o1;
            float wv[8];
#pragma unroll
            for (int e = 0; e < 8; ++e) wv[e] = __expf(-fe[e]);
            o0 = (f32x4){wv[0], wv[1], wv[2], wv[3]}; o1 = (f32x4){wv[4], wv[5], wv[6], wv[7]}; *(LAS f32x4*)(d + 64) = o0; *(LAS f32x4*)(d + 68) = o1;
            o0 = (f32x4){kk[0] * fa[0], kk[1] * fa[1], kk[2] * fa[2], kk[3] * fa[3]}; o1 = (f32x4){kk[4] * fa[4], kk[5] * fa[5], kk[6] * fa[6], kk[7] * fa[7]}; *(LAS f32x4*)(d + 128) = o0; *(LAS f32x4*)(d + 132) = o1;
            float kd[8];
#pragma unroll
            for (int e = 0; e < 8; ++e) kd[e] = fk[e] * (1.f + (fa[e] - 1.f) * kaw[e]);
            o0 = (f32x4){kd[0], kd[1], kd[2], kd[3]}; o1 = (f32x4){kd[4], kd[5], kd[6], kd[7]}; *(LAS f32x4*)(d + 192) = o0; *(LAS f32x4*)(d + 196) = o1;
            o0 = (f32x4){fr[0], fr[1], fr[2], fr[3]}; o1 = (f32x4){fr[4], fr[5], fr[6], fr[7]}; *(LAS f32x4*)(d + 256) = o0; *(LAS f32x4*)(d + 260) = o1;
            if (R.kind == 1) { o0 = (f32x4){0.f, 0.f, 0.f, 0.f}; o1 = o0; } else { o0 = (f32x4){fv[0], fv[1], fv[2], fv[3]}; o1 = (f32x4){fv[4], fv[5], fv[6], fv[7]}; }
            *(LAS f32x4*)(d + 320) = o0; *(LAS f32x4*)(d + 324) = o1;
        }
        if (c + 1 < nch) issue(c + 1);
        asm volatile("s_waitcnt lgkmcnt(0)" ::: "memory");
#pragma unroll 2
        for (int q8 = 0; q8 < 8; ++q8) {
            const LAS float* b = sm + q8 * 384;
            f32x2 A[4], W[4], Bv[4], KD[4], Rr[4]; float V[8];
            { const f32x4 x0 = *(const LAS f32x4*)(b + 8 * ks), x1 = *(const LAS f32x4*)(b + 8 * ks + 4); A[0] = (f32x2){x0.x, x0.y}; A[1] = (f32x2){x0.z, x0.w}; A[2] = (f32x2){x1.x, x1.y}; A[3] = (f32x2){x1.z, x1.w}; }
            { const f32x4 x0 = *(const LAS f32x4*)(b + 64 + 8 * ks), x1 = *(const LAS f32x4*)(b + 64 + 8 * ks + 4); W[0] = (f32x2){x0.x, x0.y}; W[1] = (f32x2){x0.z, x0.w}; W[2] = (f32x2){x1.x, x1.y}; W[3] = (f32x2){x1.z, x1.w}; }
            { const f32x4 x0 = *(const LAS f32x4*)(b + 128 + 8 * ks), x1 = *(const LAS f32x4*)(b + 128 + 8 * ks + 4); Bv[0] = (f32x2){x0.x, x0.y}; Bv[1] = (f32x2){x0.z, x0.w}; Bv[2] = (f32x2){x1.x, x1.y}; Bv[3] = (f32x2){x1.z, x1.w}; }
            { const f32x4 x0 = *(const LAS f32x4*)(b + 192 + 8 * ks), x1 = *(const LAS f32x4*)(b + 192 + 8 * ks + 4); KD[0] = (f32x2){x0.x, x0.y}; KD[1] = (f32x2){x0.z, x0.w}; KD[2] = (f32x2){x1.x, x1.y}; KD[3] = (f32x2){x1.z, x1.w}; }
            { const f32x4 x0 = *(const LAS f32x4*)(b + 256 + 8 * ks), x1 = *(const LAS f32x4*)(b + 256 + 8 * ks + 4); Rr[0] = (f32x2){x0.x, x0.y}; Rr[1] = (f32x2){x0.z, x0.w}; Rr[2] = (f32x2){x1.x, x1.y}; Rr[3] = (f32x2){x1.z, x1.w}; }
            { const f32x4 x0 = *(const LAS f32x4*)(b + 320 + 8 * rg), x1 = *(const LAS f32x4*)(b + 320 + 8 * rg + 4); V[0] = x0.x; V[1] = x0.y; V[2] = x0.z; V[3] = x0.w; V[4] = x1.x; V[5] = x1.y; V[6] = x1.z; V[7] = x1.w; }
            float sa[8];
#pragma unroll
            for (int i = 0; i < 8; ++i) { f32x2 a2 = s[i][0] * A[0]; a2 += s[i][1] * A[1]; a2 += s[i][2] * A[2]; a2 += s[i][3] * A[3]; sa[i] = a2.x + a2.y; }
#pragma unroll
            for (int i = 0; i < 8; ++i) sa[i] = sum8(sa[i]);
            float y[8];
#pragma unroll
            for (int i = 0; i < 8; ++i) {
                const f32x2 sa2 = {sa[i], sa[i]}, v2 = {V[i], V[i]};
                f32x2 y2 = {0.f, 0.f};
#pragma unroll
                for (int q = 0; q < 4; ++q) { f32x2 tq = s[i][q] * W[q]; tq += sa2 * Bv[q]; tq += v2 * KD[q]; s[i][q] = tq; y2 += tq * Rr[q]; }
                y[i] = y2.x + y2.y;
            }
            if (R.yout) {
#pragma unroll
                for (int i = 0; i < 8; ++i) y[i] = sum8(y[i]);
                if (ks == 0) {
                    const int t = R.t_first + sgn * (c * 8 + q8);
                    *(u32x4*)(R.yout + (size_t)(R.row0 + t) * D + R.h * 64 + 8 * rg) = pack8(y);
                }
            }
        }
        asm volatile("s_waitcnt lgkmcnt(0)" ::: "memory");
    }
    if (R.fin) {
#pragma unroll
        for (int i = 0; i < 8; ++i) {
            float* fp = R.fin + (8 * rg + i) * 64 + 8 * ks;
            *(f32x4*)(fp) = (f32x4){s[i][0].x, s[i][0].y, s[i][1].x, s[i][1].y}; *(f32x4*)(fp + 4) = (f32x4){s[i][2].x, s[i][2].y, s[i][3].x, s[i][3].y};
        }
    }
}
constexpr int LSEG = 128, NSEG = 16;
DI void lat_scan_ids(int scan, int& b, int& h, int& dir) { b = scan >> 5; h = (scan >> 1) & 15; dir = scan & 1; }
DI void phase_scan1(KP p, LAS float* sm, int wave, int lane) {
    const int gw = blockIdx.x * 8 + wave;
    bf16_t* Y = (bf16_t*)(p->ws + WS_Y); float* SEGF = (float*)(p->ws + WS_SEGF);
    for (int slot = gw; slot < 2048; slot += gridDim.x * 8) {
        if (slot < 1024) {
            const int b = slot >> 5, h = (slot >> 1) & 15, dir = slot & 1;
            ScanRun R; R.row0 = b * 256; R.h = h; R.dir = dir; R.t_first = dir ? 255 : 0; R.nsteps = 256; R.kind = 0; R.init = nullptr; R.init_ident = 0;
            R.yout = Y + (size_t)dir * M_ALL * D; R.fin = p->out + O_RW + (size_t)((b * 2 + dir) * 16 + h) * 4096;
            scan_run(p, R, sm, lane);
        } else {
            for (int sub = 0; sub < 2; ++sub) {
                const int q = (slot - 1024) * 2 + sub; if (q >= 1984) break;
                int scan, seg, kind;
                if (q < 1024) { scan = q >> 4; seg = q & 15; kind = 0; } else { const int q2 = q - 1024; scan = q2 / 15; seg = 1 + q2 % 15; kind = 1; }
                int b, h, dir; lat_scan_ids(scan, b, h, dir);
                ScanRun R; R.row0 = M_CTX + b * 2048; R.h = h; R.dir = dir; R.t_first = dir ? (2047 - LSEG * seg) : LSEG * seg; R.nsteps = LSEG; R.kind = kind;
                R.init = (kind == 0 && seg == 0) ? p->in[4] + (size_t)((b * 2 + dir) * 16 + h) * 4096 : nullptr; R.init_ident = kind;
                R.yout = (kind == 0 && seg == 0) ? Y + (size_t)dir * M_ALL * D : nullptr;
                R.fin = SEGF + ((size_t)(scan * NSEG + seg) * 2 + kind) * 4096;
                scan_run(p, R, sm, lane);
            }
        }
    }
}
DI void phase_combine(KP p, LAS float* sm, const int tid) {
    const float* SEGF = (const float*)(p->ws + WS_SEGF); float* TS = (float*)(p->ws + WS_TS);
    for (int scan = blockIdx.x; scan < 64; scan += gridDim.x) {
        const int i = tid >> 3, c0 = (tid & 7) * 8;
        float cur[8];
        { const float* L0 = SEGF + ((size_t)(scan * NSEG + 0) * 2 + 0) * 4096 + i * 64 + c0;
#pragma unroll
          for (int e = 0; e < 8; ++e) cur[e] = L0[e]; }
        for (int k = 1; k < NSEG; ++k) {
            float* Tk = TS + (size_t)(scan * NSEG + k) * 4096 + i * 64 + c0;
#pragma unroll
            for (int e = 0; e < 8; ++e) { Tk[e] = cur[e]; sm[i * 64 + c0 + e] = cur[e]; }
            if (k == NSEG - 1) break;
            __syncthreads();
            const float* Pk = SEGF + ((size_t)(scan * NSEG + k) * 2 + 1) * 4096;
            const float* Lk = SEGF + ((size_t)(scan * NSEG + k) * 2 + 0) * 4096 + i * 64 + c0;
            float acc[8];
#pragma unroll
            for (int e = 0; e < 8; ++e) acc[e] = Lk[e];
            for (int j = 0; j < 64; ++j) { const float tv = sm[i * 64 + j]; const f32x4 p0 = *(const f32x4*)(Pk + j * 64 + c0), p1 = *(const f32x4*)(Pk + j * 64 + c0 + 4);
                acc[0] += tv * p0.x; acc[1] += tv * p0.y; acc[2] += tv * p0.z; acc[3] += tv * p0.w; acc[4] += tv * p1.x; acc[5] += tv * p1.y; acc[6] += tv * p1.z; acc[7] += tv * p1.w; }
#pragma unroll
            for (int e = 0; e < 8; ++e) cur[e] = acc[e];
            __syncthreads();
        }
        __syncthreads();
    }
}
DI void phase_scan2(KP p, LAS float* sm, int wave, int lane) {
    bf16_t* Y = (bf16_t*)(p->ws + WS_Y); const float* TS = (const float*)(p->ws + WS_TS);
    if (wave >= 4) return;
    for (int q2 = blockIdx.x * 4 + wave; q2 < 960; q2 += gridDim.x * 4) {
        const int scan = q2 / 15, seg = 1 + q2 % 15; int b, h, dir; lat_scan_ids(scan, b, h, dir);
        ScanRun R; R.row0 = M_CTX + b * 2048; R.h = h; R.dir = dir; R.t_first = dir ? (2047 - LSEG * seg) : LSEG * seg; R.nsteps = LSEG; R.kind = 0;
        R.init = TS + (size_t)(scan * NSEG + seg) * 4096; R.init_ident = 0; R.yout = Y + (size_t)dir * M_ALL * D; R.fin = nullptr;
        scan_run(p, R, sm, lane);
    }
}
DI void phase_rwkv_post(KP p, const WaveCtx& w) {
    const bf16_t* RKV = (const bf16_t*)(p->ws + WS_B); const bf16_t* AA = (const bf16_t*)(p->ws + WS_AA); const bf16_t* Y = (const bf16_t*)(p->ws + WS_Y);
    const bf16_t* Gt = (const bf16_t*)(p->ws + WS_RG); bf16_t* AO = (bf16_t*)(p->ws + WS_RAO);
    for (int u = w.gw; u < M_ALL * 2; u += w.ngw) {
        const int row = u >> 1, c0 = (u & 1) * 512 + w.lane * 8;
        float yf[8], yb[8], r[8], k[8], v[8], a0[8], a1[8], g[8];
        unpack8(*(const u32x4*)(Y + (size_t)row * D + c0), yf); unpack8(*(const u32x4*)(Y + (size_t)(M_ALL + row) * D + c0), yb);
        unpack8(*(const u32x4*)(RKV + (size_t)row * 3072 + c0), r); unpack8(*(const u32x4*)(RKV + (size_t)row * 3072 + 1024 + c0), k); unpack8(*(const u32x4*)(RKV + (size_t)row * 3072 + 2048 + c0), v);
        unpack8(*(const u32x4*)(AA + (size_t)row * D + c0), a0); unpack8(*(const u32x4*)(AA + (size_t)(M_ALL + row) * D + c0), a1);
        unpack8(*(const u32x4*)(Gt + (size_t)row * D + c0), g);
        float y[8], sy = 0.f, bo = 0.f;
#pragma unroll
        for (int e = 0; e < 8; ++e) { y[e] = yf[e] + yb[e]; sy += y[e];
            const float ka = p->in[30][c0 + e]; bo += r[e] * p->in[31][c0 + e] * k[e] * (2.f + (a0[e] + a1[e] - 2.f) * ka); }
        const float mu = sum8(sy) * (1.f / 64.f); bo = sum8(bo);
        float sv = 0.f;
#pragma unroll
        for (int e = 0; e < 8; ++e) { y[e] -= mu; sv += y[e] * y[e]; }
        const float rstd = rsqrtf(sum8(sv) * (1.f / 64.f) + 64e-5f);
        float o[8];
#pragma unroll
        for (int e = 0; e < 8; ++e) o[e] = (y[e] * rstd * p->in[32][c0 + e] + p->in[33][c0 + e] + bo * v[e]) * g[e];
        *(u32x4*)(AO + (size_t)row * D + c0) = pack8(o);
    }
}

#define GAS __attribute__((address_space(1)))
#define XB_TMO      128
#define XB_XCNT(j)  (256  + 64 * (j))
#define XB_XSUB(j)  (1280 + 64 * (j))
#define XB_XGEN(j)  (2304 + 64 * (j))
#define XB_TOP      3328
#define XB_TOPGEN   3392
#define XCD_BAR_WORDS 3456
#define XB_SPIN_CAP (1u << 18)

__device__ __forceinline__ unsigned xb_ld(unsigned* p)              { return __hip_atomic_load(p, __ATOMIC_RELAXED, __HIP_MEMORY_SCOPE_AGENT); }
__device__ __forceinline__ unsigned xb_add(unsigned* p, unsigned v) { return __hip_atomic_fetch_add(p, v, __ATOMIC_RELAXED, __HIP_MEMORY_SCOPE_AGENT); }
__device__ __forceinline__ unsigned xb_xcc_id() { return (unsigned)__builtin_amdgcn_s_getreg((3 << 11) | 20) & 0xFu; }
#define XB_SPIN(cond, bar) do { unsigned _sp = 0; while (cond) { __builtin_amdgcn_s_sleep(1); \
    if ((++_sp & 255u) == 0u) { if (xb_ld(&(bar)[XB_TMO])) break; if (_sp > XB_SPIN_CAP) { atomicAdd(&(bar)[XB_TMO], 1u); break; } } } } while (0)

struct XcdBarrier {
    unsigned* bar; unsigned x;
    volatile LAS unsigned* st;
};

__device__ __forceinline__ XcdBarrier xcd_barrier_post(unsigned* bar, volatile LAS unsigned* st) {
    XcdBarrier b; b.bar = bar; b.x = xb_xcc_id(); b.st = st;
    if (threadIdx.x == 0) (void)xb_add(&bar[XB_XCNT(b.x)], 1u);
    return b;
}
__device__ __forceinline__ void xcd_barrier_complete(unsigned* bar, unsigned x, unsigned& nloc, unsigned& nx) {
    const unsigned G = gridDim.x * gridDim.y * gridDim.z;
    unsigned sum, cnt, mine, sp = 0u;
    for (;;) {
        sum = 0u; cnt = 0u; mine = 0u;
#pragma unroll
        for (unsigned j = 0; j < 16; ++j) { const unsigned c = xb_ld(&bar[XB_XCNT(j)]); sum += c; cnt += (c > 0u) ? 1u : 0u; mine = (j == x) ? c : mine; }
        if (sum == G) break;
        __builtin_amdgcn_s_sleep(1);
        if ((++sp & 255u) == 0u) { if (xb_ld(&bar[XB_TMO])) break; if (sp > XB_SPIN_CAP) { atomicAdd(&bar[XB_TMO], 1u); break; } }
    }
    nloc = mine > 0u ? mine : 1u; nx = cnt > 0u ? cnt : 1u;
}

__device__ __forceinline__ void xcd_barrier(const XcdBarrier& b) {
    asm volatile("s_waitcnt vmcnt(0)" ::: "memory");
    __syncthreads();
    if (threadIdx.x == 0) {
        unsigned* bar = b.bar;
        __builtin_amdgcn_s_waitcnt(0);
        unsigned nloc = b.st[0], nx = b.st[1];
        if (nloc == 0u) { xcd_barrier_complete(bar, b.x, nloc, nx); b.st[0] = nloc; b.st[1] = nx; }
        const unsigned old = xb_add(&bar[XB_XSUB(b.x)], 1u);
        const unsigned gen = old / nloc;
        if (old + 1u == (gen + 1u) * nloc) {
            __builtin_amdgcn_fence(__ATOMIC_RELEASE, "agent");
            asm volatile("s_waitcnt vmcnt(0)" ::: "memory");
            const unsigned og = xb_add(&bar[XB_TOP], 1u);
            const unsigned tg = og / nx;
            if (og + 1u == (tg + 1u) * nx) xb_add(&bar[XB_TOPGEN], 1u);
            else XB_SPIN(xb_ld(&bar[XB_TOPGEN]) == tg, bar);
            __builtin_amdgcn_fence(__ATOMIC_ACQUIRE, "agent");
            xb_add(&bar[XB_XGEN(b.x)], 1u);
            asm volatile("s_waitcnt vmcnt(0)" ::: "memory");
        } else {
            XB_SPIN(xb_ld(&bar[XB_XGEN(b.x)]) == gen, bar);
            __builtin_amdgcn_fence(__ATOMIC_ACQUIRE, "agent");
            asm volatile("s_waitcnt vmcnt(0)" ::: "memory");
        }
    }
    __syncthreads();
}


constexpr int LDS_BYTES = 147456;
constexpr int NPHASES = 37;
constexpr int LDS_BST = 139264;

#ifndef N_LAUNCH_MODE
#define N_LAUNCH_MODE 1
#endif
enum Op { OP_P0 = 0, OP_NORM, OP_GEMM_QKV, OP_QKPREP, OP_ATTN, OP_GEMM_WO, OP_NORM_R, OP_GEMM_S1, OP_GEMM_S2A, OP_GEMM_S2B, OP_SCAN1, OP_COMBINE, OP_SCAN2, OP_POST, OP_NORM_MLP, OP_GEMM_UP, OP_GEMM_DOWN };
#ifndef PHMASK
#define PHMASK 0xFFFFFFFFu
#endif
__host__ __device__ inline void decode_phase(int pc, int& layer, int& op) {
    if (pc == 0) { layer = 0; op = OP_P0; return; }
    int r = pc - 1;
    if (r < 8) layer = 0; else if (r < 20) { layer = 1; r -= 8; } else if (r < 28) { layer = 2; r -= 20; } else { layer = 3; r -= 28; }
    if (layer != 1) { op = (r < 5) ? (OP_NORM + r) : (OP_NORM_MLP + (r - 5)); }
    else { op = (r < 8) ? (OP_NORM_R + r) : (r == 8 ? OP_GEMM_WO : OP_NORM_MLP + (r - 9)); }
}
DI void run_op(KP p, int layer, int op, LAS unsigned char* lds, const int tid) {
        const int lane = tid & 63, wave = __builtin_amdgcn_readfirstlane(tid >> 6);
        WaveCtx w; w.gw = blockIdx.x * 8 + wave; w.ngw = gridDim.x * 8; w.lane = lane; w.scr = (LAS float*)(lds + wave * 16384);
        const int kind = layer % 3, j = layer / 3;
        const float* modl = (const float*)(p->ws + WS_MOD) + (size_t)layer * 3 * MODW;
        int gk = 0;
        const bf16_t* gA = nullptr; const bf16_t* gB = nullptr; int lda = 0, ldb = 0, gN = 0, gK = 0;
        EpiAct EA{nullptr, 0, 0, nullptr, 0, nullptr, nullptr}; EpiRes ER{p->out + O_X, nullptr};
        if (!((PHMASK >> op) & 1u)) op = -1;
        switch (op) {
        case OP_P0: phase_mod(p, lds, tid); convert_mixer_weights(p, w, 0); break;
        case OP_NORM: if (layer > 0) convert_mixer_weights(p, w, layer); phase_norm(p, w, layer, 0); break;
        case OP_GEMM_QKV: { const int ldq = kind == 0 ? 3072 : 1536; gk = 1; gA = (const bf16_t*)(p->ws + WS_A); lda = D; gB = (const bf16_t*)(p->ws + WS_WQKVT); ldb = D; gN = ldq; gK = D;
            EA.O = (bf16_t*)(p->ws + WS_QKV); EA.ldc = ldq; EA.mode = 0; } break;
        case OP_QKPREP: { const AttnCfg cfg = make_cfg(p, kind, j); phase_qkprep(p, w, cfg, lds + wave * 16384); } break;
        case OP_ATTN: if (kind == 0) phase_attn_da(p, layer, wave, lane, (LAS float*)(lds + wave * 16384)); else phase_attn_swa(p, wave, lane); break;
        case OP_GEMM_WO: gk = 2; gA = (const bf16_t*)(p->ws + (kind == 1 ? WS_RAO : WS_AO)); lda = D; gB = (const bf16_t*)(p->ws + (kind == 1 ? WS_RWO : WS_WOT)); ldb = D; gN = D; gK = D; ER.gate3 = modl + 2 * D; break;
        case OP_NORM_R: convert_mixer_weights(p, w, layer); phase_norm_rwkv(p, w, layer); break;
        case OP_GEMM_S1: gk = 1; gA = (const bf16_t*)(p->ws + WS_A); lda = 2048; gB = (const bf16_t*)(p->ws + WS_S1T); ldb = 2048; gN = 3584; gK = 2048;
            EA.O = (bf16_t*)(p->ws + WS_B); EA.ldc = 3072; EA.mode = 2; EA.O2 = (bf16_t*)(p->ws + WS_LORA); EA.ldc2 = 512; break;
        case OP_GEMM_S2A: gk = 1; gA = (const bf16_t*)(p->ws + WS_LORA); lda = 512; gB = (const bf16_t*)(p->ws + WS_S2T); ldb = 256; gN = 4096; gK = 256;
            EA.O = (bf16_t*)(p->ws + WS_E); EA.ldc = D; EA.mode = 3; EA.O2 = (bf16_t*)(p->ws + WS_AA); EA.ldc2 = D; EA.b0 = p->in[21]; EA.b1 = p->in[24]; break;
        case OP_GEMM_S2B: gk = 1; gA = (const bf16_t*)(p->ws + WS_LORA) + 256; lda = 512; gB = (const bf16_t*)(p->ws + WS_G2T); ldb = 256; gN = D; gK = 256;
            EA.O = (bf16_t*)(p->ws + WS_RG); EA.ldc = D; EA.mode = 0; break;
        case OP_SCAN1: phase_scan1(p, (LAS float*)(lds + wave * 12288), wave, lane); break;
        case OP_COMBINE: phase_combine(p, (LAS float*)lds, tid); break;
        case OP_SCAN2: phase_scan2(p, (LAS float*)(lds + wave * 12288), wave, lane); break;
        case OP_POST: phase_rwkv_post(p, w); break;
        case OP_NORM_MLP: convert_mlp_weights(p, w, layer); phase_norm(p, w, layer, 1); break;
        case OP_GEMM_UP: gk = 1; gA = (const bf16_t*)(p->ws + WS_A); lda = D; gB = (const bf16_t*)(p->ws + WS_W1T); ldb = D; gN = FFD; gK = D;
            EA.O = (bf16_t*)(p->ws + WS_B); EA.ldc = FFD; EA.mode = 1; break;
        case OP_GEMM_DOWN: gk = 2; gA = (const bf16_t*)(p->ws + WS_B); lda = FFD; gB = (const bf16_t*)(p->ws + WS_W2T); ldb = FFD; gN = D; gK = FFD; ER.gate3 = modl + 5 * D; break;
        default: break;
        }
        if (gk == 1) run_gemm(lds, gA, lda, gB, ldb, gN, gK, EA, tid);
        else if (gk == 2) run_gemm(lds, gA, lda, gB, ldb, gN, gK, ER, tid);
}

#if N_LAUNCH_MODE == 1
__global__ void __launch_bounds__(512, 2) trunk_fwd(Params p_) {
    extern __shared__ __attribute__((aligned(16))) unsigned char lds_raw[];
    LAS unsigned char* lds = (LAS unsigned char*)lds_raw;
    cg::grid_group grid = cg::this_grid();
    const int ph_lo = p_.ph_lo, ph_hi = p_.ph_hi;
    volatile LAS unsigned* bst = (volatile LAS unsigned*)(lds + LDS_BST);
    if (threadIdx.x < 2) bst[threadIdx.x] = 0u;
    __syncthreads();
    XcdBarrier xbar = xcd_barrier_post((unsigned*)(p_.ws + WS_BAR), bst);
    for (int pc = ph_lo; pc < ph_hi; ++pc) {
        KP p = (KP)__builtin_amdgcn_kernarg_segment_ptr(); asm volatile("" : "+s"(p));
        int layer, op; decode_phase(pc, layer, op);
        int tid = threadIdx.x; asm volatile("" : "+v"(tid));
        run_op(p, layer, op, lds, tid);
        if (pc + 1 < ph_hi) { if (pc == ph_lo) grid.sync(); else xcd_barrier(xbar); }
    }
}
#else
template <int OP> __global__ void __launch_bounds__(512, 2) k_op(Params p_) {
    extern __shared__ __attribute__((aligned(16))) unsigned char lds_raw[];
    KP p = (KP)__builtin_amdgcn_kernarg_segment_ptr();
    run_op(p, p_.ph_lo, OP, (LAS unsigned char*)lds_raw, threadIdx.x);
}

#endif
extern "C" void kernel_launch(void* const* d_in, const int* in_sizes, int n_in, void* d_out, int out_size, void* d_ws, size_t ws_size, hipStream_t stream) {
    static int grid = 0;
    if (grid == 0) {
        if (n_in != 40 || ws_size < WS_END || out_size != 54525952) { fprintf(stderr, "kernel_launch: unexpected problem (n_in %d, ws %zu, out %d)\n", n_in, ws_size, out_size); grid = -1; return; }
        int dev = 0, cus = 0, per_cu = 0;
        if (hipGetDevice(&dev) != hipSuccess || hipDeviceGetAttribute(&cus, hipDeviceAttributeMultiprocessorCount, dev) != hipSuccess) { grid = -1; return; }
#if N_LAUNCH_MODE == 1
        if (hipFuncSetAttribute((const void*)trunk_fwd, hipFuncAttributeMaxDynamicSharedMemorySize, LDS_BYTES) != hipSuccess) { fprintf(stderr, "kernel_launch: hipFuncSetAttribute failed\n"); grid = -1; return; }
        if (hipOccupancyMaxActiveBlocksPerMultiprocessor(&per_cu, (const void*)trunk_fwd, 512, LDS_BYTES) != hipSuccess || per_cu < 1) { fprintf(stderr, "kernel_launch: occupancy query says %d\n", per_cu); grid = -1; return; }
#else
        per_cu = 1;
#endif
        grid = cus * per_cu;
        if (grid > 256) grid = 256;
    }
    if (grid < 0) return;
    if (hipMemsetAsync((char*)d_ws + WS_BAR, 0, 16384, stream) != hipSuccess) { fprintf(stderr, "kernel_launch: memset failed\n"); return; }
    Params p{};
    for (int i = 0; i < 40; ++i) p.in[i] = (const float*)d_in[i];
    p.out = (float*)d_out; p.ws = (unsigned char*)d_ws;
#if N_LAUNCH_MODE == 1
    p.ph_lo = 0; p.ph_hi = NPHASES;
    void* args[] = {&p};
    hipError_t e = hipLaunchCooperativeKernel((const void*)trunk_fwd, dim3(grid), dim3(512), args, LDS_BYTES, stream);
    if (e != hipSuccess) fprintf(stderr, "cooperative launch failed: %s (grid %d)\n", hipGetErrorString(e), grid);
#else
    for (int ph = 0; ph < NPHASES; ++ph) {
        int layer, op; decode_phase(ph, layer, op);
        p.ph_lo = layer; p.ph_hi = 0;
#define LOP(X) case X: { static bool once##X = false; if (!once##X) { (void)hipFuncSetAttribute((const void*)k_op<X>, hipFuncAttributeMaxDynamicSharedMemorySize, LDS_BYTES); once##X = true; } hipLaunchKernelGGL(k_op<X>, dim3(grid), dim3(512), LDS_BYTES, stream, p); } break;
        switch (op) { LOP(0) LOP(1) LOP(2) LOP(3) LOP(4) LOP(5) LOP(6) LOP(7) LOP(8) LOP(9) LOP(10) LOP(11) LOP(12) LOP(13) LOP(14) LOP(15) LOP(16) default: break; }
#undef LOP
    }
#endif
}
```

Before: 3.506 ms.

## Retile K/V into MFMA-fragment layout, prefetch K, and rebalance attention work

Writes K (context cache and fresh keys) and transposed V into 32-row tile-contiguous layouts so each lane loads its MFMA fragment with unit-stride addresses. K fragments for the next tile are prefetched, and V fragments are loaded at the top of each iteration. The online-softmax rescale is skipped when no lane's maximum grows. When the grid is 256 blocks, attention work is assigned statically per XCD, and the two differential-attention maps run on separate waves that merge through LDS. The scan-combine loop stages P in LDS with register prefetch, and a repmask option is added to repeat phases for timing (off by default). The new layouts need an extra workspace region and change the indexing of every consumer.

```diff
diff --git a/kernel.hip b/kernel.hip
--- a/kernel.hip
+++ b/kernel.hip
@@ -182,7 +182,7 @@
 constexpr size_t WS_LORA = WS_B + 72 * MiB;
 constexpr size_t WS_RG = WS_A, WS_RAO = WS_A + 24 * MiB, WS_TS = WS_A + 24 * MiB;
 constexpr size_t WS_E = WS_C, WS_AA = WS_C + 48 * MiB, WS_Y = WS_C + 96 * MiB;
-constexpr size_t WS_VTC = WS_C, WS_VTL = WS_C + 32 * MiB, WS_KC = WS_C + 48 * MiB;
+constexpr size_t WS_VTC = WS_C, WS_VTL = WS_C + 32 * MiB, WS_KC = WS_C + 48 * MiB, WS_KF = WS_C + 64 * MiB;
 constexpr size_t WS_S1T = WS_W;
 constexpr size_t WS_S2T = WS_W + 14 * MiB;
 constexpr size_t WS_G2T = WS_W + 16 * MiB;
@@ -192,7 +192,7 @@
 constexpr float LOG2E = 1.4426950408889634f;
 constexpr float QSCALE = 0.125f * LOG2E;
 
-struct Params { const float* in[40]; float* out; unsigned char* ws; int ph_lo, ph_hi; };
+struct Params { const float* in[40]; float* out; unsigned char* ws; int ph_lo, ph_hi, repmask, pad; };
 typedef const __attribute__((address_space(4))) Params* KP;
 
 DI unsigned cvtpk(float lo, float hi) { f32x2 v = {lo, hi}; bf16x2_t b = __builtin_convertvector(v, bf16x2_t); return __builtin_bit_cast(unsigned, b); }
@@ -455,7 +455,7 @@
 }
 
 DI void phase_qkprep(KP p, const WaveCtx& w, const AttnCfg& c, LAS unsigned char* lds_wave) {
-    bf16_t* QKV = (bf16_t*)(p->ws + WS_QKV);
+    bf16_t* QKV = (bf16_t*)(p->ws + WS_QKV); bf16_t* Kf = (bf16_t*)(p->ws + WS_KF);
     const float* rc = (const float*)(p->ws + WS_ROPE); const float* rs = rc + 2048 * 32;
     const int lane = w.lane, g = lane >> 1, half = lane & 1;
     const int ng = c.nq + c.nk;
@@ -486,12 +486,20 @@
 #pragma unroll
                 for (int q4 = 0; q4 < 8; ++q4) *(f32x4*)(ko + 4 * q4) = (f32x4){v[4 * q4], v[4 * q4 + 1], v[4 * q4 + 2], v[4 * q4 + 3]};
             }
-            const float qs = isq ? QSCALE : 1.f;
-#pragma unroll
-            for (int q4 = 0; q4 < 4; ++q4) { float f[8];
-#pragma unroll
-                for (int e = 0; e < 8; ++e) f[e] = v[8 * q4 + e] * qs;
-                *(u32x4*)(src + 8 * q4) = pack8(f); }
+            if (isq) {
+#pragma unroll
+                for (int q4 = 0; q4 < 4; ++q4) { float f[8];
+#pragma unroll
+                    for (int e = 0; e < 8; ++e) f[e] = v[8 * q4 + e] * QSCALE;
+                    *(u32x4*)(src + 8 * q4) = pack8(f); }
+            } else {
+                bf16_t* kd = Kf + ((size_t)(row >> 5) * c.nk + (g - c.nq)) * 2048 + (row & 31) * 8;
+#pragma unroll
+                for (int q4 = 0; q4 < 4; ++q4) { float f[8];
+#pragma unroll
+                    for (int e = 0; e < 8; ++e) f[e] = v[8 * q4 + e];
+                    *(u32x4*)(kd + (half * 2 + (q4 >> 1)) * 512 + (q4 & 1) * 256) = pack8(f); }
+            }
         }
         if (!lat) {
             const bf16_t* vs = QKV + (size_t)row * c.ldq + 1024 + c.nk * 64;
@@ -507,7 +515,8 @@
             const float* s = c.ck + ((size_t)(b * c.kl + c.j) * 256 + t) * kw + cc;
             const f32x4 a = *(const f32x4*)s, bq = *(const f32x4*)(s + 4);
             u32x4 o; o.x = cvtpk(a.x, a.y); o.y = cvtpk(a.z, a.w); o.z = cvtpk(bq.x, bq.y); o.w = cvtpk(bq.z, bq.w);
-            *(u32x4*)(Kc + (size_t)r * kw + cc) = o;
+            const int gk = cc >> 6, cl = cc & 63;
+            *(u32x4*)(Kc + ((size_t)(r >> 5) * c.nk + gk) * 2048 + (cl >> 4) * 512 + ((cl >> 3) & 1) * 256 + (r & 31) * 8) = o;
         }
     }
     {
@@ -530,16 +539,16 @@
                 d[0] = wv.x; d[1] = wv.y; d[2] = wv.z; d[3] = wv.w;
             }
             asm volatile("s_waitcnt lgkmcnt(0)" ::: "memory");
-            bf16_t* dst; int ldv;
-            if (kindt == 0) { dst = VtC + (size_t)((seq * c.nvh + vh) * c.dv) * 256 + blk * 32; ldv = 256; }
-            else { dst = VtL + (size_t)((seq * c.nvh + vh) * c.dv) * 2304 + (kindt == 1 ? 256 : 0) + blk * 32; ldv = 2304; }
+            bf16_t* dst;
+            if (kindt == 0) dst = VtC + (size_t)((seq * c.nvh + vh) * c.dv) * 256 + (size_t)blk * 32 * c.dv;
+            else dst = VtL + (size_t)((seq * c.nvh + vh) * c.dv) * 2304 + (size_t)((kindt == 1 ? 8 : 0) + blk) * 32 * c.dv;
             for (int id = lane; id < c.dv * 4; id += 64) {
-                const int d = id >> 2, cch = id & 3, sl = cch >> 1, hi = cch & 1;
+                const int r = id & 31, hi = (id >> 5) & 1, sl = (id >> 6) & 1, d = (id >> 7) * 32 + r;
                 unsigned short e[8];
 #pragma unroll
                 for (int q = 0; q < 8; ++q) { const int kv = 16 * sl + 8 * (q >> 2) + 4 * hi + (q & 3); e[q] = T[kv * pitch + d]; }
                 u32x4 o; o.x = e[0] | ((unsigned)e[1] << 16); o.y = e[2] | ((unsigned)e[3] << 16); o.z = e[4] | ((unsigned)e[5] << 16); o.w = e[6] | ((unsigned)e[7] << 16);
-                *(u32x4*)(dst + (size_t)d * ldv + cch * 8) = o;
+                *(u32x4*)(dst + (size_t)id * 8) = o;
             }
             asm volatile("s_waitcnt lgkmcnt(0)" ::: "memory");
         }
@@ -550,44 +559,53 @@
 DI int crow(int r, int hi) { return (r & 3) + 8 * (r >> 2) + 4 * hi; }
 
 template <int NDT, bool MASK>
-DI void attn_seg(f32x16 (&o)[NDT], float& m, float& l, const bf16x8 (&qr)[4], const bf16_t* K, int ldk, const bf16_t* Vt, int ldv, int ntiles, int r32, int hi, int qpos, int kpos0) {
+DI void attn_seg(f32x16 (&o)[NDT], float& m, float& l, const bf16x8 (&qr)[4], const bf16_t* K, int kts, const bf16_t* Vt, int ntiles, int lane, int hi, int qpos, int kpos0) {
+    const bf16_t* kp = K + lane * 8;
+    const bf16_t* vp = Vt + lane * 8;
+    bf16x8 kf[4];
+#pragma unroll
+    for (int d0 = 0; d0 < 4; ++d0) kf[d0] = *(const bf16x8*)(kp + 512 * d0);
     for (int t = 0; t < ntiles; ++t) {
-        const bf16_t* kp = K + (size_t)(t * 32 + r32) * ldk + 8 * hi;
-        bf16x8 kf[4];
-#pragma unroll
-        for (int d0 = 0; d0 < 4; ++d0) kf[d0] = *(const bf16x8*)(kp + 16 * d0);
+        bf16x8 vf[NDT][2];
+#pragma unroll
+        for (int dt = 0; dt < NDT; ++dt) { vf[dt][0] = *(const bf16x8*)(vp + (size_t)(t * NDT + dt) * 1024); vf[dt][1] = *(const bf16x8*)(vp + (size_t)(t * NDT + dt) * 1024 + 512); }
         f32x16 pr;
 #pragma unroll
         for (int r = 0; r < 16; ++r) pr[r] = 0.f;
 #pragma unroll
         for (int d0 = 0; d0 < 4; ++d0) pr = MFMA32(kf[d0], qr[d0], pr);
+        if (t + 1 < ntiles) {
+            const bf16_t* kn = kp + (size_t)(t + 1) * kts;
+#pragma unroll
+            for (int d0 = 0; d0 < 4; ++d0) kf[d0] = *(const bf16x8*)(kn + 512 * d0);
+        }
         if (MASK) {
 #pragma unroll
             for (int r = 0; r < 16; ++r) { const int dl = kpos0 + t * 32 + crow(r, hi) - qpos; if (dl > 128 || dl < -128) pr[r] = -1e30f; }
         }
-        float mx = pr[0];
-#pragma unroll
-        for (int r = 1; r < 16; ++r) mx = fmaxf(mx, pr[r]);
+        float mx = fmaxf(fmaxf(pr[0], pr[1]), fmaxf(pr[2], pr[3]));
+#pragma unroll
+        for (int r = 4; r < 16; r += 4) mx = fmaxf(mx, fmaxf(fmaxf(pr[r], pr[r + 1]), fmaxf(pr[r + 2], pr[r + 3])));
         mx = fmaxf(mx, __shfl_xor(mx, 32));
-        const float mn = fmaxf(m, mx);
-        const float alpha = __builtin_amdgcn_exp2f(m - mn);
-        m = mn;
+        if (__builtin_amdgcn_ballot_w64(mx > m) != 0ull) {
+            const float mn = fmaxf(m, mx);
+            const float alpha = __builtin_amdgcn_exp2f(m - mn);
+            m = mn; l *= alpha;
+#pragma unroll
+            for (int dt = 0; dt < NDT; ++dt)
+#pragma unroll
+                for (int r = 0; r < 16; ++r) o[dt][r] *= alpha;
+        }
         float rsum = 0.f;
 #pragma unroll
-        for (int r = 0; r < 16; ++r) { pr[r] = __builtin_amdgcn_exp2f(pr[r] - mn); rsum += pr[r]; }
-        l = l * alpha + rsum;
-#pragma unroll
-        for (int dt = 0; dt < NDT; ++dt)
-#pragma unroll
-            for (int r = 0; r < 16; ++r) o[dt][r] *= alpha;
+        for (int r = 0; r < 16; ++r) { pr[r] = __builtin_amdgcn_exp2f(pr[r] - m); rsum += pr[r]; }
+        l += rsum;
         bf16x8 pb[2];
 #pragma unroll
         for (int s = 0; s < 2; ++s) { u32x4 wv; wv.x = cvtpk(pr[8 * s], pr[8 * s + 1]); wv.y = cvtpk(pr[8 * s + 2], pr[8 * s + 3]); wv.z = cvtpk(pr[8 * s + 4], pr[8 * s + 5]); wv.w = cvtpk(pr[8 * s + 6], pr[8 * s + 7]); pb[s] = __builtin_bit_cast(bf16x8, wv); }
 #pragma unroll
         for (int dt = 0; dt < NDT; ++dt) {
-            const bf16_t* vp = Vt + (size_t)(dt * 32 + r32) * ldv + t * 32 + hi * 8;
-            const bf16x8 v0 = *(const bf16x8*)(vp), v1 = *(const bf16x8*)(vp + 16);
-            o[dt] = MFMA32(v0, pb[0], o[dt]); o[dt] = MFMA32(v1, pb[1], o[dt]);
+            o[dt] = MFMA32(vf[dt][0], pb[0], o[dt]); o[dt] = MFMA32(vf[dt][1], pb[1], o[dt]);
         }
     }
 }
@@ -602,40 +620,65 @@
         for (int r = 0; r < 16; ++r) o[dt][r] = 0.f;
 }
 
-DI void da_unit(KP p, int layer, bool is_lat, int b, int h, int qb, int lane, float lam, float lam_init, LAS float* osm) {
+DI void da_unit(KP p, int layer, bool is_lat, int b, int h, int qb, int lane, float lam, float lam_init, LAS float* osm, int mpsel) {
     const int j = layer / 3;
-    const bf16_t* QKV = (const bf16_t*)(p->ws + WS_QKV); const bf16_t* Kc = (const bf16_t*)(p->ws + WS_KC);
+    const bf16_t* QKV = (const bf16_t*)(p->ws + WS_QKV); const bf16_t* Kc = (const bf16_t*)(p->ws + WS_KC); const bf16_t* Kf = (const bf16_t*)(p->ws + WS_KF);
     const bf16_t* VtC = (const bf16_t*)(p->ws + WS_VTC); const bf16_t* VtL = (const bf16_t*)(p->ws + WS_VTL);
     bf16_t* AO = (bf16_t*)(p->ws + WS_AO);
-    const int r32 = lane & 31, hi = lane >> 5;
     const int row0 = (is_lat ? M_CTX + b * 2048 : b * 256) + qb * 32;
     const int seq0 = is_lat ? M_CTX + b * 2048 : b * 256;
     f32x16 o2[4];
-    for (int mp = 0; mp < 2; ++mp) {
+    const int mp_lo = mpsel < 0 ? 0 : mpsel, mp_hi = mpsel < 0 ? 2 : mpsel + 1;
+#pragma unroll 1
+    for (int mp = mp_lo; mp < mp_hi; ++mp) {
+        int r32 = lane & 31, hi = lane >> 5; asm volatile("" : "+v"(r32), "+v"(hi));
         bf16x8 qr[4]; load_q(qr, QKV + (size_t)row0 * 3072 + h * 128 + mp * 64, 3072, r32, hi);
         float m = -1e30f, l = 0.f; zero_o<4>(o2);
+        const int gsel = h * 2 + mp;
         if (is_lat) {
             const bf16_t* vt = VtL + (size_t)((b * 8 + h) * 128) * 2304;
-            attn_seg<4, false>(o2, m, l, qr, Kc + (size_t)(b * 256) * 1024 + h * 128 + mp * 64, 1024, vt, 2304, 8, r32, hi, 0, 0);
-            attn_seg<4, false>(o2, m, l, qr, QKV + (size_t)seq0 * 3072 + 1024 + h * 128 + mp * 64, 3072, vt + 256, 2304, 64, r32, hi, 0, 0);
+            attn_seg<4, false>(o2, m, l, qr, Kc + ((size_t)(b * 8) * 16 + gsel) * 2048, 16 * 2048, vt, 8, lane, hi, 0, 0);
+            attn_seg<4, false>(o2, m, l, qr, Kf + ((size_t)(seq0 >> 5) * 16 + gsel) * 2048, 16 * 2048, vt + 8 * 4096, 64, lane, hi, 0, 0);
         } else {
-            attn_seg<4, false>(o2, m, l, qr, QKV + (size_t)seq0 * 3072 + 1024 + h * 128 + mp * 64, 3072, VtC + (size_t)((b * 8 + h) * 128) * 256, 256, 8, r32, hi, 0, 0);
+            attn_seg<4, false>(o2, m, l, qr, Kf + ((size_t)(seq0 >> 5) * 16 + gsel) * 2048, 16 * 2048, VtC + (size_t)((b * 8 + h) * 128) * 256, 8, lane, hi, 0, 0);
         }
         l += __shfl_xor(l, 32);
         const float il = 1.f / l;
-        if (mp == 0) {
+        if (mpsel < 0) {
+            if (mp == 0) {
+#pragma unroll
+                for (int dt = 0; dt < 4; ++dt)
+#pragma unroll
+                    for (int r = 0; r < 16; ++r) osm[(dt * 16 + r) * 64 + lane] = o2[dt][r] * il;
+            } else {
+#pragma unroll
+                for (int dt = 0; dt < 4; ++dt)
+#pragma unroll
+                    for (int r = 0; r < 16; ++r) o2[dt][r] = osm[(dt * 16 + r) * 64 + lane] - lam * o2[dt][r] * il;
+            }
+        } else {
 #pragma unroll
             for (int dt = 0; dt < 4; ++dt)
 #pragma unroll
-                for (int r = 0; r < 16; ++r) osm[(dt * 16 + r) * 64 + lane] = o2[dt][r] * il;
-        } else {
-#pragma unroll
-            for (int dt = 0; dt < 4; ++dt)
-#pragma unroll
-                for (int r = 0; r < 16; ++r) o2[dt][r] = osm[(dt * 16 + r) * 64 + lane] - lam * o2[dt][r] * il;
-        }
+                for (int r = 0; r < 16; ++r) o2[dt][r] *= il;
+        }
+    }
+    if (mpsel == 1) {
+#pragma unroll
+        for (int dt = 0; dt < 4; ++dt)
+#pragma unroll
+            for (int r = 0; r < 16; ++r) osm[(dt * 16 + r) * 64 + lane] = o2[dt][r];
+    }
+    if (mpsel >= 0) {
+        asm volatile("s_waitcnt lgkmcnt(0)\n\ts_barrier" ::: "memory");
+        if (mpsel == 1) return;
+#pragma unroll
+        for (int dt = 0; dt < 4; ++dt)
+#pragma unroll
+            for (int r = 0; r < 16; ++r) o2[dt][r] -= lam * osm[(dt * 16 + r) * 64 + lane];
     }
     f32x16 (&o1)[4] = o2;
+    int r32 = lane & 31, hi = lane >> 5; asm volatile("" : "+v"(r32), "+v"(hi));
     float ss = 0.f;
 #pragma unroll
     for (int dt = 0; dt < 4; ++dt)
@@ -661,32 +704,36 @@
     const float lam_init = 0.8f - 0.6f * expf(-0.3f * (float)layer);
     const float lam = expf(s1) - expf(s2) + lam_init;
     const int G = gridDim.x;
-    if (wave < 4) {
-        for (int u = blockIdx.x * 4 + wave; u < 1024; u += G * 4) { const int qb = u & 63, bh = u >> 6; da_unit(p, layer, true, bh >> 3, bh & 7, qb, lane, lam, lam_init, osm); }
+    if (G == 256) {
+        const int x = blockIdx.x & 7, slot = blockIdx.x >> 3;
+        {
+            const int idx = slot * 4 + (wave & 3); const int bh = 2 * x + (idx >> 6), qb = idx & 63;
+            da_unit(p, layer, true, bh >> 3, bh & 7, qb, lane, lam, lam_init, osm - (wave >> 2) * 4 * 4096, wave >> 2);
+        }
+        { const int bh = x * 32 + slot; da_unit(p, layer, false, bh >> 3, bh & 7, wave, lane, lam, lam_init, osm, -1); }
     } else {
-        for (int u = blockIdx.x * 4 + (wave - 4); u < 2048; u += G * 4) {
-            const int bh = u >> 3, qb = u & 7;
-            da_unit(p, layer, false, bh >> 3, bh & 7, qb, lane, lam, lam_init, osm);
-        }
+        if (wave < 4) { for (int u = blockIdx.x * 4 + wave; u < 1024; u += G * 4) { const int qb = u & 63, bh = u >> 6; da_unit(p, layer, true, bh >> 3, bh & 7, qb, lane, lam, lam_init, osm, -1); } }
+        else { for (int u = blockIdx.x * 4 + (wave - 4); u < 2048; u += G * 4) { const int bh = u >> 3, qb = u & 7; da_unit(p, layer, false, bh >> 3, bh & 7, qb, lane, lam, lam_init, osm, -1); } }
     }
 }
 
 DI void swa_unit(KP p, bool is_lat, int b, int qh, int qb, int lane) {
-    const bf16_t* QKV = (const bf16_t*)(p->ws + WS_QKV); const bf16_t* Kc = (const bf16_t*)(p->ws + WS_KC);
+    const bf16_t* QKV = (const bf16_t*)(p->ws + WS_QKV); const bf16_t* Kc = (const bf16_t*)(p->ws + WS_KC); const bf16_t* Kf = (const bf16_t*)(p->ws + WS_KF);
     const bf16_t* VtC = (const bf16_t*)(p->ws + WS_VTC); const bf16_t* VtL = (const bf16_t*)(p->ws + WS_VTL);
     bf16_t* AO = (bf16_t*)(p->ws + WS_AO);
-    const int r32 = lane & 31, hi = lane >> 5, kvh = qh >> 2;
+    int r32 = lane & 31, hi = lane >> 5; asm volatile("" : "+v"(r32), "+v"(hi));
+    const int kvh = qh >> 2;
     const int seq0 = is_lat ? M_CTX + b * 2048 : b * 256;
     const int row0 = seq0 + qb * 32;
     bf16x8 qr[4]; load_q(qr, QKV + (size_t)row0 * 1536 + qh * 64, 1536, r32, hi);
     f32x16 o[2]; zero_o<2>(o); float m = -1e30f, l = 0.f;
     if (is_lat) {
         const bf16_t* vt = VtL + (size_t)((b * 4 + kvh) * 64) * 2304;
-        attn_seg<2, false>(o, m, l, qr, Kc + (size_t)(b * 256) * 256 + kvh * 64, 256, vt, 2304, 8, r32, hi, 0, 0);
+        attn_seg<2, false>(o, m, l, qr, Kc + ((size_t)(b * 8) * 4 + kvh) * 2048, 4 * 2048, vt, 8, lane, hi, 0, 0);
         const int q0 = qb * 32; int t0 = q0 - 128; if (t0 < 0) t0 = 0; int t1 = q0 + 160; if (t1 > 2048) t1 = 2048;
-        attn_seg<2, true>(o, m, l, qr, QKV + (size_t)(seq0 + t0) * 1536 + 1024 + kvh * 64, 1536, vt + 256 + t0, 2304, (t1 - t0) >> 5, r32, hi, q0 + r32, t0);
+        attn_seg<2, true>(o, m, l, qr, Kf + ((size_t)((seq0 + t0) >> 5) * 4 + kvh) * 2048, 4 * 2048, vt + (size_t)(8 + (t0 >> 5)) * 2048, (t1 - t0) >> 5, lane, hi, q0 + r32, t0);
     } else {
-        attn_seg<2, false>(o, m, l, qr, QKV + (size_t)seq0 * 1536 + 1024 + kvh * 64, 1536, VtC + (size_t)((b * 4 + kvh) * 64) * 256, 256, 8, r32, hi, 0, 0);
+        attn_seg<2, false>(o, m, l, qr, Kf + ((size_t)(seq0 >> 5) * 4 + kvh) * 2048, 4 * 2048, VtC + (size_t)((b * 4 + kvh) * 64) * 256, 8, lane, hi, 0, 0);
     }
     l += __shfl_xor(l, 32);
     l += __builtin_amdgcn_exp2f(p->in[38][qh] * LOG2E - m);
@@ -703,8 +750,14 @@
 }
 DI void phase_attn_swa(KP p, int wave, int lane) {
     const int G = gridDim.x;
-    for (int u = blockIdx.x * 8 + wave; u < 2048; u += G * 8) { const int qb = u & 63, bq = u >> 6; swa_unit(p, true, bq >> 4, bq & 15, qb, lane); }
-    for (int u = blockIdx.x * 8 + wave; u < 4096; u += G * 8) { const int qb = u & 7, bq = u >> 3; swa_unit(p, false, bq >> 4, bq & 15, qb, lane); }
+    if (G == 256) {
+        const int x = blockIdx.x & 7, slot = blockIdx.x >> 3;
+        { const int idx = slot * 8 + wave; const int qh = (x & 3) * 4 + (idx >> 6), qb = idx & 63; swa_unit(p, true, x >> 2, qh, qb, lane); }
+        for (int it = 0; it < 2; ++it) { const int pair = x * 64 + slot * 2 + it; swa_unit(p, false, pair >> 4, pair & 15, wave, lane); }
+    } else {
+        for (int u = blockIdx.x * 8 + wave; u < 2048; u += G * 8) { const int qb = u & 63, bq = u >> 6; swa_unit(p, true, bq >> 4, bq & 15, qb, lane); }
+        for (int u = blockIdx.x * 8 + wave; u < 4096; u += G * 8) { const int qb = u & 7, bq = u >> 3; swa_unit(p, false, bq >> 4, bq & 15, qb, lane); }
+    }
 }
 
 struct ScanRun {
@@ -848,30 +901,36 @@
 }
 DI void phase_combine(KP p, LAS float* sm, const int tid) {
     const float* SEGF = (const float*)(p->ws + WS_SEGF); float* TS = (float*)(p->ws + WS_TS);
+    LAS float* smT = sm; LAS float* smP = sm + 4096;
     for (int scan = blockIdx.x; scan < 64; scan += gridDim.x) {
         const int i = tid >> 3, c0 = (tid & 7) * 8;
         float cur[8];
-        { const float* L0 = SEGF + ((size_t)(scan * NSEG + 0) * 2 + 0) * 4096 + i * 64 + c0;
+        { const float* L0 = SEGF + ((size_t)(scan * NSEG + 0) * 2 + 0) * 4096 + tid * 8;
 #pragma unroll
           for (int e = 0; e < 8; ++e) cur[e] = L0[e]; }
+        f32x4 pn0, pn1, ln0, ln1;
+        { const float* Pk = SEGF + ((size_t)(scan * NSEG + 1) * 2 + 1) * 4096 + tid * 8; pn0 = *(const f32x4*)Pk; pn1 = *(const f32x4*)(Pk + 4);
+          const float* Lk = SEGF + ((size_t)(scan * NSEG + 1) * 2 + 0) * 4096 + tid * 8; ln0 = *(const f32x4*)Lk; ln1 = *(const f32x4*)(Lk + 4); }
         for (int k = 1; k < NSEG; ++k) {
-            float* Tk = TS + (size_t)(scan * NSEG + k) * 4096 + i * 64 + c0;
-#pragma unroll
-            for (int e = 0; e < 8; ++e) { Tk[e] = cur[e]; sm[i * 64 + c0 + e] = cur[e]; }
+            float* Tk = TS + (size_t)(scan * NSEG + k) * 4096 + tid * 8;
+            *(f32x4*)Tk = (f32x4){cur[0], cur[1], cur[2], cur[3]}; *(f32x4*)(Tk + 4) = (f32x4){cur[4], cur[5], cur[6], cur[7]};
             if (k == NSEG - 1) break;
-            __syncthreads();
-            const float* Pk = SEGF + ((size_t)(scan * NSEG + k) * 2 + 1) * 4096;
-            const float* Lk = SEGF + ((size_t)(scan * NSEG + k) * 2 + 0) * 4096 + i * 64 + c0;
-            float acc[8];
-#pragma unroll
-            for (int e = 0; e < 8; ++e) acc[e] = Lk[e];
-            for (int j = 0; j < 64; ++j) { const float tv = sm[i * 64 + j]; const f32x4 p0 = *(const f32x4*)(Pk + j * 64 + c0), p1 = *(const f32x4*)(Pk + j * 64 + c0 + 4);
+            *(LAS f32x4*)(smT + tid * 8) = (f32x4){cur[0], cur[1], cur[2], cur[3]}; *(LAS f32x4*)(smT + tid * 8 + 4) = (f32x4){cur[4], cur[5], cur[6], cur[7]};
+            *(LAS f32x4*)(smP + tid * 8) = pn0; *(LAS f32x4*)(smP + tid * 8 + 4) = pn1;
+            float acc[8] = {ln0.x, ln0.y, ln0.z, ln0.w, ln1.x, ln1.y, ln1.z, ln1.w};
+            if (k + 1 < NSEG - 1) {
+                const float* Pk = SEGF + ((size_t)(scan * NSEG + k + 1) * 2 + 1) * 4096 + tid * 8; pn0 = *(const f32x4*)Pk; pn1 = *(const f32x4*)(Pk + 4);
+                const float* Lk = SEGF + ((size_t)(scan * NSEG + k + 1) * 2 + 0) * 4096 + tid * 8; ln0 = *(const f32x4*)Lk; ln1 = *(const f32x4*)(Lk + 4);
+            }
+            asm volatile("s_waitcnt lgkmcnt(0)\n\ts_barrier" ::: "memory");
+#pragma unroll 8
+            for (int j = 0; j < 64; ++j) { const float tv = smT[i * 64 + j]; const f32x4 p0 = *(const LAS f32x4*)(smP + j * 64 + c0), p1 = *(const LAS f32x4*)(smP + j * 64 + c0 + 4);
                 acc[0] += tv * p0.x; acc[1] += tv * p0.y; acc[2] += tv * p0.z; acc[3] += tv * p0.w; acc[4] += tv * p1.x; acc[5] += tv * p1.y; acc[6] += tv * p1.z; acc[7] += tv * p1.w; }
 #pragma unroll
             for (int e = 0; e < 8; ++e) cur[e] = acc[e];
-            __syncthreads();
-        }
-        __syncthreads();
+            asm volatile("s_waitcnt lgkmcnt(0)\n\ts_barrier" ::: "memory");
+        }
+        asm volatile("s_waitcnt lgkmcnt(0)\n\ts_barrier" ::: "memory");
     }
 }
 DI void phase_scan2(KP p, LAS float* sm, int wave, int lane) {
@@ -984,6 +1043,9 @@
 constexpr int NPHASES = 37;
 constexpr int LDS_BST = 139264;
 
+#ifndef REPMASK
+#define REPMASK 0
+#endif
 #ifndef N_LAUNCH_MODE
 #define N_LAUNCH_MODE 1
 #endif
@@ -1049,8 +1111,11 @@
     for (int pc = ph_lo; pc < ph_hi; ++pc) {
         KP p = (KP)__builtin_amdgcn_kernarg_segment_ptr(); asm volatile("" : "+s"(p));
         int layer, op; decode_phase(pc, layer, op);
-        int tid = threadIdx.x; asm volatile("" : "+v"(tid));
-        run_op(p, layer, op, lds, tid);
+        const int nrep = (((p->repmask >> op) & 1) && ((((p->repmask >> 20) & 0xF) == 0) || ((p->repmask >> (20 + layer)) & 1))) ? 2 : 1;
+        for (int rep = 0; rep < nrep; ++rep) {
+            int tid = threadIdx.x; asm volatile("" : "+v"(tid));
+            run_op(p, layer, op, lds, tid);
+        }
         if (pc + 1 < ph_hi) { if (pc == ph_lo) grid.sync(); else xcd_barrier(xbar); }
     }
 }
@@ -1081,7 +1146,7 @@
     if (hipMemsetAsync((char*)d_ws + WS_BAR, 0, 16384, stream) != hipSuccess) { fprintf(stderr, "kernel_launch: memset failed\n"); return; }
     Params p{};
     for (int i = 0; i < 40; ++i) p.in[i] = (const float*)d_in[i];
-    p.out = (float*)d_out; p.ws = (unsigned char*)d_ws;
+    p.out = (float*)d_out; p.ws = (unsigned char*)d_ws; p.repmask = REPMASK; p.pad = 0;
 #if N_LAUNCH_MODE == 1
     p.ph_lo = 0; p.ph_hi = NPHASES;
     void* args[] = {&p};
```

After: 2.894 ms. 1.21x faster.
